# Kernel tuning notes

Hardware: AMD Instinct MI355X
Metric: run time of the kernel (lower is better)

## Reference

```python
"""One inference step of a 4-layer hybrid decoder trunk (prompt group + sample group, shared weights).

Even layers: one combined input projection whose columns are split between
  A) HGRN2 gated linear recurrence with state expansion (4 heads, key/forget dim 128, value dim 128), and
  B) Conformer convolution module (GLU -> causal depthwise conv width 31 -> LayerNorm over channels -> swish),
  outputs concatenated into one output projection.
Odd layers: C) LFM2-style short gated convolution y = W_out(B * conv3(C * (W_in x))).
Every mixer and the SwiGLU channel mixer use DeepNorm post-normalisation x <- LN(alpha*x + f(x)).

Inputs:
  x_prompt    (BATCH, SEQ, D_MODEL)
  x_sample    (DEC_BATCH, DEC_SEQ, D_MODEL)
  state_hgrn  (N_EVEN, DEC_BATCH, HGRN_HEADS, HGRN_DK, HGRN_DV)  recurrent matrix state after PAST_LEN tokens
  state_conf  (N_EVEN, DEC_BATCH, CONF_KERNEL-1, CONF_WIDTH)      last 30 GLU outputs (depthwise-conv inputs)
  state_sconv (N_ODD, DEC_BATCH, SC_KERNEL-1, SC_WIDTH)          last 2 gated inputs C*x of the short conv
  followed by the weights.
Output tuple:
  (y_prompt (BATCH, SEQ, D_MODEL),
   y_sample (DEC_BATCH, DEC_SEQ, D_MODEL),
   new_hgrn_prompt  (N_EVEN, BATCH, HGRN_HEADS, HGRN_DK, HGRN_DV),
   new_conf_prompt  (N_EVEN, BATCH, CONF_KERNEL-1, CONF_WIDTH),
   new_sconv_prompt (N_ODD, BATCH, SC_KERNEL-1, SC_WIDTH),
   new_hgrn_sample  (N_EVEN, DEC_BATCH, HGRN_HEADS, HGRN_DK, HGRN_DV),
   new_conf_sample  (N_EVEN, DEC_BATCH, CONF_KERNEL-1, CONF_WIDTH),
   new_sconv_sample (N_ODD, DEC_BATCH, SC_KERNEL-1, SC_WIDTH))
"""
import math
import jax, jax.numpy as jnp
from jax import lax

D_MODEL = 1024
BATCH = 8
SEQ = 2048
DEPTH = 4
DEC_BATCH = 128
DEC_SEQ = 1

N_EVEN = (DEPTH + 1) // 2
N_ODD = DEPTH // 2
HGRN_WIDTH = D_MODEL // 2
HGRN_EXPAND = 128
HGRN_HEADS = HGRN_WIDTH // HGRN_EXPAND
HGRN_DK = HGRN_EXPAND
HGRN_DV = HGRN_WIDTH // HGRN_HEADS
HGRN_CHUNK = 64
CONF_WIDTH = D_MODEL - HGRN_WIDTH
CONF_KERNEL = 31
SC_WIDTH = D_MODEL
SC_KERNEL = 3
D_FF = 256 * math.ceil(8 * D_MODEL / 3 / 256)
EVEN_IN = 4 * HGRN_WIDTH + 2 * CONF_WIDTH
ALPHA = (2 * DEPTH) ** 0.25
BETA = (8 * DEPTH) ** -0.25
LN_EPS = 1e-5
RMS_EPS = 1e-6


def _layernorm(x, w, b):
    xf = x.astype(jnp.float32)
    mu = jnp.mean(xf, axis=-1, keepdims=True)
    var = jnp.mean(jnp.square(xf - mu), axis=-1, keepdims=True)
    return ((xf - mu) * lax.rsqrt(var + LN_EPS) * w.astype(jnp.float32) + b.astype(jnp.float32)).astype(x.dtype)


def _causal_dwconv(u_ext, w):
    c = u_ext.shape[-1]
    return lax.conv_general_dilated(u_ext, w.astype(u_ext.dtype)[:, None, :], window_strides=(1,), padding='VALID',
                                    dimension_numbers=('NWC', 'WIO', 'NWC'), feature_group_count=c)


def _hgrn2_recurrence(q, k, v, g, s0):
    """S_t = diag(exp g_t) S_{t-1} + k_t v_t^T ; o_t = S_t^T q_t, evaluated chunkwise.
    q, k, g: (B, T, H, DK); v: (B, T, H, DV); s0: (B, H, DK, DV). Returns o (B,T,H,DV), S_T."""
    bsz, t_len, n_h = q.shape[:3]
    L = math.gcd(t_len, HGRN_CHUNK)
    n = t_len // L

    def to_chunks(a):
        return a.reshape(bsz, n, L, n_h, a.shape[-1]).transpose(1, 0, 3, 2, 4)

    tri = jnp.tril(jnp.ones((L, L), dtype=bool))

    def step(S, inp):
        qc, kc, vc, gc = inp
        b = jnp.cumsum(gc, axis=2)
        o = jnp.einsum('bhtk,bhkv->bhtv', qc * jnp.exp(b), S)
        diff = b[:, :, :, None, :] - b[:, :, None, :, :]
        decay = jnp.exp(jnp.where(tri[:, :, None], diff, -jnp.inf))
        scores = jnp.einsum('bhtk,bhsk,bhtsk->bhts', qc, kc, decay)
        o = o + jnp.einsum('bhts,bhsv->bhtv', scores, vc)
        b_last = b[:, :, -1:, :]
        S = jnp.exp(b_last[:, :, 0, :, None]) * S + jnp.einsum('bhsk,bhsv->bhkv', kc * jnp.exp(b_last - b), vc)
        return S, o

    s_final, o = lax.scan(step, s0.astype(jnp.float32), (to_chunks(q), to_chunks(k), to_chunks(v), to_chunks(g)))
    o = o.transpose(1, 0, 3, 2, 4).reshape(bsz, t_len, n_h, v.shape[-1])
    return o, s_final


def _even_mixer(x, s0, conf_buf, w_in, w_out, lb, gnorm_w, dw_w, dw_b, cln_w, cln_b):
    bsz, t_len, _ = x.shape
    f32 = jnp.float32
    p = x @ w_in
    hw = HGRN_WIDTH
    zq = p[..., 0:hw]
    zf = p[..., hw:2 * hw]
    vi = p[..., 2 * hw:3 * hw]
    zg = p[..., 3 * hw:4 * hw]
    ca = p[..., 4 * hw:4 * hw + CONF_WIDTH]
    cg = p[..., 4 * hw + CONF_WIDTH:]
    zf32 = zf.astype(f32)
    lb = lb.astype(f32)
    logf = jnp.logaddexp(jnp.log(lb), jnp.log1p(-lb) + jax.nn.log_sigmoid(zf32))
    kk = (1.0 - lb) * jax.nn.sigmoid(-zf32)
    qq = jax.nn.silu(zq.astype(f32)) * (HGRN_DK ** -0.5)
    shp_k = (bsz, t_len, HGRN_HEADS, HGRN_DK)
    o, s_new = _hgrn2_recurrence(qq.reshape(shp_k), kk.reshape(shp_k),
                                 vi.astype(f32).reshape(bsz, t_len, HGRN_HEADS, HGRN_DV),
                                 logf.reshape(shp_k), s0)
    o = o * lax.rsqrt(jnp.mean(jnp.square(o), axis=-1, keepdims=True) + RMS_EPS) * gnorm_w.astype(f32)
    o = o.reshape(bsz, t_len, HGRN_WIDTH) * jax.nn.silu(zg.astype(f32))
    u = ca * jax.nn.sigmoid(cg)
    u_ext = jnp.concatenate([conf_buf.astype(u.dtype), u], axis=1)
    c = _causal_dwconv(u_ext, dw_w) + dw_b
    c = jax.nn.silu(_layernorm(c, cln_w, cln_b))
    y = jnp.concatenate([o.astype(x.dtype), c.astype(x.dtype)], axis=-1) @ w_out
    return y, s_new.astype(s0.dtype), u_ext[:, -(CONF_KERNEL - 1):].astype(conf_buf.dtype)


def _odd_mixer(x, sc_buf, w_in, conv_w, w_out):
    p = x @ w_in
    bg = p[..., :SC_WIDTH]
    cg = p[..., SC_WIDTH:2 * SC_WIDTH]
    xv = p[..., 2 * SC_WIDTH:]
    z = cg * xv
    z_ext = jnp.concatenate([sc_buf.astype(z.dtype), z], axis=1)
    y = bg * _causal_dwconv(z_ext, conv_w)
    return y @ w_out, z_ext[:, -(SC_KERNEL - 1):].astype(sc_buf.dtype)


def _swiglu(x, w1, w3, w2):
    return (jax.nn.silu(x @ w1) * (x @ w3)) @ w2


def _trunk(x, s_hgrn, s_conf, s_sconv, lbs, w_in_even, w_out_even, hgrn_gnorm_w, conf_dw_w, conf_dw_b,
           conf_ln_w, conf_ln_b, sc_w_in, sc_conv_w, sc_w_out, ffn_w1, ffn_w3, ffn_w2,
           ln_mix_w, ln_mix_b, ln_ffn_w, ln_ffn_b):
    new_h, new_c, new_s = [], [], []
    for l in range(DEPTH):
        if l % 2 == 0:
            e = l // 2
            m, sh, cb = _even_mixer(x, s_hgrn[e], s_conf[e], w_in_even[e], w_out_even[e], lbs[e],
                                    hgrn_gnorm_w[e], conf_dw_w[e], conf_dw_b[e], conf_ln_w[e], conf_ln_b[e])
            new_h.append(sh)
            new_c.append(cb)
        else:
            o = l // 2
            m, sb = _odd_mixer(x, s_sconv[o], sc_w_in[o], sc_conv_w[o], sc_w_out[o])
            new_s.append(sb)
        x = _layernorm(ALPHA * x + m, ln_mix_w[l], ln_mix_b[l])
        x = _layernorm(ALPHA * x + _swiglu(x, ffn_w1[l], ffn_w3[l], ffn_w2[l]), ln_ffn_w[l], ln_ffn_b[l])
    return x, jnp.stack(new_h), jnp.stack(new_c), jnp.stack(new_s)


def setup_inputs(seed: int = 0) -> dict:
    key = jax.random.key(seed)
    ks = jax.random.split(key, 32)
    nrm = lambda k, shp, s: jax.random.normal(k, shp, jnp.float32) * s
    d = D_MODEL
    even_col_scale = jnp.concatenate([
        jnp.ones((2 * HGRN_WIDTH,)), jnp.full((HGRN_WIDTH,), BETA), jnp.ones((HGRN_WIDTH,)),
        jnp.full((CONF_WIDTH,), BETA), jnp.ones((CONF_WIDTH,))]).astype(jnp.float32)
    sc_col_scale = jnp.concatenate([jnp.ones((2 * SC_WIDTH,)), jnp.full((SC_WIDTH,), BETA)]).astype(jnp.float32)
    return {
        "x_prompt": nrm(ks[0], (BATCH, SEQ, d), 1.0),
        "x_sample": nrm(ks[1], (DEC_BATCH, DEC_SEQ, d), 1.0),
        "state_hgrn": nrm(ks[2], (N_EVEN, DEC_BATCH, HGRN_HEADS, HGRN_DK, HGRN_DV), 0.3),
        "state_conf": nrm(ks[3], (N_EVEN, DEC_BATCH, CONF_KERNEL - 1, CONF_WIDTH), 0.5),
        "state_sconv": nrm(ks[4], (N_ODD, DEC_BATCH, SC_KERNEL - 1, SC_WIDTH), 0.5),
        "w_in_even": nrm(ks[5], (N_EVEN, d, EVEN_IN), d ** -0.5) * even_col_scale,
        "w_out_even": nrm(ks[6], (N_EVEN, HGRN_WIDTH + CONF_WIDTH, d), (HGRN_WIDTH + CONF_WIDTH) ** -0.5 * BETA),
        "hgrn_lb_logits": nrm(ks[7], (N_EVEN, HGRN_WIDTH), 0.1),
        "hgrn_gnorm_w": 1.0 + nrm(ks[8], (N_EVEN, HGRN_DV), 0.05),
        "conf_dw_w": nrm(ks[9], (N_EVEN, CONF_KERNEL, CONF_WIDTH), CONF_KERNEL ** -0.5),
        "conf_dw_b": nrm(ks[10], (N_EVEN, CONF_WIDTH), 0.02),
        "conf_ln_w": 1.0 + nrm(ks[11], (N_EVEN, CONF_WIDTH), 0.05),
        "conf_ln_b": nrm(ks[12], (N_EVEN, CONF_WIDTH), 0.02),
        "sc_w_in": nrm(ks[13], (N_ODD, d, 3 * SC_WIDTH), d ** -0.5) * sc_col_scale,
        "sc_conv_w": nrm(ks[14], (N_ODD, SC_KERNEL, SC_WIDTH), SC_KERNEL ** -0.5),
        "sc_w_out": nrm(ks[15], (N_ODD, SC_WIDTH, d), SC_WIDTH ** -0.5 * BETA),
        "ffn_w1": nrm(ks[16], (DEPTH, d, D_FF), d ** -0.5),
        "ffn_w3": nrm(ks[17], (DEPTH, d, D_FF), d ** -0.5 * BETA),
        "ffn_w2": nrm(ks[18], (DEPTH, D_FF, d), D_FF ** -0.5 * BETA),
        "ln_mix_w": 1.0 + nrm(ks[19], (DEPTH, d), 0.05),
        "ln_mix_b": nrm(ks[20], (DEPTH, d), 0.02),
        "ln_ffn_w": 1.0 + nrm(ks[21], (DEPTH, d), 0.05),
        "ln_ffn_b": nrm(ks[22], (DEPTH, d), 0.02),
    }


def reference(x_prompt, x_sample, state_hgrn, state_conf, state_sconv, w_in_even, w_out_even, hgrn_lb_logits,
              hgrn_gnorm_w, conf_dw_w, conf_dw_b, conf_ln_w, conf_ln_b, sc_w_in, sc_conv_w, sc_w_out,
              ffn_w1, ffn_w3, ffn_w2, ln_mix_w, ln_mix_b, ln_ffn_w, ln_ffn_b):
    lbs = jnp.cumsum(jax.nn.softmax(hgrn_lb_logits.astype(jnp.float32), axis=0), axis=0)
    lbs = lbs - lbs[0:1]
    weights = (w_in_even, w_out_even, hgrn_gnorm_w, conf_dw_w, conf_dw_b, conf_ln_w, conf_ln_b,
               sc_w_in, sc_conv_w, sc_w_out, ffn_w1, ffn_w3, ffn_w2, ln_mix_w, ln_mix_b, ln_ffn_w, ln_ffn_b)
    zh = jnp.zeros((N_EVEN, BATCH, HGRN_HEADS, HGRN_DK, HGRN_DV), state_hgrn.dtype)
    zc = jnp.zeros((N_EVEN, BATCH, CONF_KERNEL - 1, CONF_WIDTH), state_conf.dtype)
    zs = jnp.zeros((N_ODD, BATCH, SC_KERNEL - 1, SC_WIDTH), state_sconv.dtype)
    y_prompt, h_p, c_p, s_p = _trunk(x_prompt, zh, zc, zs, lbs, *weights)
    y_sample, h_s, c_s, s_s = _trunk(x_sample, state_hgrn, state_conf, state_sconv, lbs, *weights)
    return (y_prompt, y_sample, h_p, c_p, s_p, h_s, c_s, s_s)
```

## Files before the change

kernel.hip:

```cpp
#include <hip/hip_runtime.h>
#include <cstdio>
#include <cstdint>
__device__ __forceinline__ int lane_id_now() { int l; asm volatile("v_mbcnt_lo_u32_b32 %0, -1, 0\n\tv_mbcnt_hi_u32_b32 %0, -1, %0" : "=v"(l)); return l; }
namespace pg8 {
#define PG8_LAS __attribute__((address_space(3)))
typedef unsigned short bf16_t;
typedef short bf16x8 __attribute__((ext_vector_type(8)));
typedef float f32x4 __attribute__((ext_vector_type(4)));
typedef unsigned u32x4 __attribute__((ext_vector_type(4)));
constexpr int BM = 256, BK = 64, HALF = 128, HTB = HALF * BK * 2  , STAGE_BYTES = 8 * HTB, NXCD = 8, WGM = 8;

__host__ __device__ __forceinline__ int lds_byte(int r, int c) { const int st = (r >> 4) * 2 + (c >> 5), rr = r & 15, cc = c & 31, ob = rr * 64 + cc * 2; return st * 1024 + (ob ^ (((ob >> 9) & 1) << 5)); }
__host__ __device__ __forceinline__ void stage_rc(int b, int& R, int& C) { const int st = b / 1024, sb = b % 1024, swz = sb ^ (((sb >> 9) & 1) << 5); R = (st >> 1) * 16 + swz / 64; C = (st & 1) * 32 + (swz % 64) / 2; }
__host__ __device__ __forceinline__ int perm32(int rho) { const int n = rho >> 4, i = rho & 15; return 8 * (i >> 2) + 4 * n + (i & 3); }

struct Unit { int pm, pn; };
struct Gemm { const bf16_t* A; const bf16_t* Bt; int M, N, K; };

struct StaticOrder {
    int nM, nN, nwg, G, c;
    __host__ __device__ void init(int M, int N, int G_, int c_) { nM = M / BM; nN = N / BM; nwg = nM * nN; G = G_; c = c_; }
    __host__ __device__ bool next(int i, Unit& u) const {
        const long L = (long)i * G + c; if (L >= nwg) return false;
        int wgid = (int)L; { const int q = nwg / NXCD, r = nwg % NXCD, xcd = wgid % NXCD, off = wgid / NXCD; wgid = (xcd < r ? xcd * (q + 1) : r * (q + 1) + (xcd - r) * q) + off; }
        const int nig = WGM * nN, gid = wgid / nig, fm = gid * WGM, gsz = (nM - fm) < WGM ? (nM - fm) : WGM;
        u.pm = fm + ((wgid % nig) % gsz); u.pn = (wgid % nig) / gsz; return true;
    }
    __device__ __forceinline__ void a_ready(const Unit&) const {}
    __device__ __forceinline__ void done(const Unit&) const {}
};

__device__ __forceinline__ unsigned cvt_pk_bf16(float lo, float hi) { unsigned r; asm volatile("v_cvt_pk_bf16_f32 %0, %1, %2" : "=v"(r) : "v"(lo), "v"(hi)); return r; }
typedef float f32x2 __attribute__((ext_vector_type(2)));
#define EPI_RETIRE() __builtin_amdgcn_s_waitcnt(0x0F70)
constexpr int MP_ = 16384, NSMP_ = 128;
constexpr float LN_EPS_ = 1e-5f, ALPHA_ = 1.6817928305074292f;
__device__ __forceinline__ float bf_lo(unsigned w) { return __uint_as_float(w << 16); }
__device__ __forceinline__ float bf_hi(unsigned w) { return __uint_as_float(w & 0xffff0000u); }
__device__ __forceinline__ float fsig(float x) { return __builtin_amdgcn_rcpf(1.f + __expf(-x)); }
__device__ __forceinline__ float fsilu(float x) { return x * fsig(x); }
__device__ __forceinline__ f32x4 vsig(const f32x4& x) { const f32x4 t = x * -1.4426950408889634f; f32x4 e;
#pragma unroll
    for (int j = 0; j < 4; ++j) e[j] = __builtin_amdgcn_exp2f(t[j]);
    e = e + 1.f; f32x4 r;
#pragma unroll
    for (int j = 0; j < 4; ++j) r[j] = __builtin_amdgcn_rcpf(e[j]);
    return r; }
__device__ __forceinline__ f32x4 vsilu(const f32x4& x) { return x * vsig(x); }
__device__ __forceinline__ f32x4 vlogf_gate(const f32x4& lb, const f32x4& x) { const f32x4 y = (1.f - lb) * vsig(x) + lb; f32x4 r;
#pragma unroll
    for (int j = 0; j < 4; ++j) r[j] = fmaxf(__builtin_amdgcn_logf(y[j]) * 0.6931471805599453f, -60.f);
    return r; }
struct LnIn { const float* stats; const float* c1; const float* c2; };
__device__ __forceinline__ void ln_row(const float* stats, int row, float& rA, float& rB) {
    const f32x2 s = *(const f32x2*)(stats + 2 * (size_t)row);
    const float mu = s.x * (1.f / 1024.f), var = fmaxf(s.y * (1.f / 1024.f) - mu * mu, 0.f);
    rA = __builtin_amdgcn_rsqf(var + LN_EPS_); rB = -rA * mu;
}
constexpr int EPV_OFF = 132096, EPV_BYTES = 4096;
__device__ __forceinline__ void glds4_asm(const void* gsrc, unsigned lds_dst) { unsigned keep;
    asm volatile("s_mov_b32 %0, m0\n\ts_mov_b32 m0, %2\n\ts_nop 0\n\tglobal_load_lds_dword %1, off\n\ts_mov_b32 m0, %0" : "=&s"(keep) : "v"(gsrc), "s"(lds_dst) : "memory"); }
template <class Epi> __device__ __forceinline__ void epi_prefetch(const Epi& E, int pm, int pn, unsigned ev_wave, int tid) {
    glds4_asm(E.pf_stats() + (size_t)pm * 512 + tid, ev_wave);
    glds4_asm((tid < 256 ? E.pf_c1() : E.pf_c2() - 256) + pn * 256 + tid, ev_wave + 2048u);
}
__device__ __forceinline__ void ln_row_lds(const PG8_LAS unsigned char* ev, int rl, float& rA, float& rB) {
    const f32x2 s = *(const PG8_LAS f32x2*)(ev + rl * 8);
    const float mu = s.x * (1.f / 1024.f), var = fmaxf(s.y * (1.f / 1024.f) - mu * mu, 0.f);
    rA = __builtin_amdgcn_rsqf(var + LN_EPS_); rB = -rA * mu;
}
#define EPV_K(dst1, dst2) do { _Pragma("unroll") for (int bj = 0; bj < 2; ++bj) _Pragma("unroll") for (int n = 0; n < 2; ++n) { \
        dst1[bj][n] = *(const PG8_LAS f32x4*)(ev + 2048 + (wc * 32 + 8 * fq + bj * HALF + 4 * n) * 4); dst2[bj][n] = *(const PG8_LAS f32x4*)(ev + 3072 + (wc * 32 + 8 * fq + bj * HALF + 4 * n) * 4); } } while (0)
__device__ __forceinline__ void ln_rows8(const float* stats, int row0, float (&rA)[8], float (&rB)[8]) {
    f32x2 sv[8];
#pragma unroll
    for (int q = 0; q < 8; ++q) sv[q] = *(const f32x2*)(stats + 2 * (size_t)(row0 + (q >> 2) * HALF + (q & 3) * 16));
#pragma unroll
    for (int q = 0; q < 8; ++q) { const float mu = sv[q].x * (1.f / 1024.f), var = fmaxf(sv[q].y * (1.f / 1024.f) - mu * mu, 0.f); rA[q] = __builtin_amdgcn_rsqf(var + LN_EPS_); rB[q] = -rA[q] * mu; }
}
__device__ __forceinline__ void ln_rows4(const float* stats, int rowh, float (&rA)[4], float (&rB)[4]) {
    f32x2 sv[4];
#pragma unroll
    for (int q = 0; q < 4; ++q) sv[q] = *(const f32x2*)(stats + 2 * (size_t)(rowh + q * 16));
#pragma unroll
    for (int q = 0; q < 4; ++q) { const float mu = sv[q].x * (1.f / 1024.f), var = fmaxf(sv[q].y * (1.f / 1024.f) - mu * mu, 0.f); rA[q] = __builtin_amdgcn_rsqf(var + LN_EPS_); rB[q] = -rA[q] * mu; }
}
__device__ __forceinline__ u32x4 pack8(const f32x4& v0, const f32x4& v1) { u32x4 w; w.x = cvt_pk_bf16(v0[0], v0[1]); w.y = cvt_pk_bf16(v0[2], v0[3]); w.z = cvt_pk_bf16(v1[0], v1[1]); w.w = cvt_pk_bf16(v1[2], v1[3]); return w; }

struct EpiEvenIn {
    static constexpr bool PERM = true, AFTER_DRAIN = false;
    __device__ __forceinline__ const float* pf_stats() const { return ln.stats; } __device__ __forceinline__ const float* pf_c1() const { return ln.c1; } __device__ __forceinline__ const float* pf_c2() const { return ln.c2; }
    LnIn ln; bf16_t* PB; const float* lb; float* newc_p; float* newc_s;
    __device__ __forceinline__ void operator()(const f32x4 (&acc)[2][2][4][2], const Unit& u, int wr, int wc, int fr, int fq, int rowmask, const PG8_LAS unsigned char* ev) const {
        const int pn = u.pn, row0 = u.pm * BM + wr * 64 + fr, gcol0 = pn * BM + wc * 32 + 8 * fq;
        f32x4 k1[2][2], k2[2][2]; EPV_K(k1, k2);
        const int rl0 = wr * 64 + fr;
        if (pn < 8) {
            const int type = pn >> 1;
#define EVEN_ROWS(FN) do { _Pragma("unroll") for (int ai = 0; ai < 2; ++ai) { \
                _Pragma("unroll") for (int m = 0; m < 4; ++m) { if (!((rowmask >> (ai * 4 + m)) & 1)) continue; const int row = row0 + ai * HALF + m * 16; float rA, rB; ln_row_lds(ev, rl0 + ai * HALF + m * 16, rA, rB); \
                    bf16_t* rowp = PB + (size_t)row * 2560 + gcol0; \
                    _Pragma("unroll") for (int bj = 0; bj < 2; ++bj) { f32x4 v[2]; \
                        _Pragma("unroll") for (int n = 0; n < 2; ++n) { const f32x4 xv = acc[ai][bj][m][n] * rA + (k1[bj][n] * rB + k2[bj][n]); v[n] = FN; } \
                        *(u32x4*)(rowp + bj * HALF) = pack8(v[0], v[1]); } } } } while (0)
            if (type == 0) EVEN_ROWS(vsilu(xv) * 0.08838834764831845f);
            else if (type == 1) { f32x4 lbv[2][2];
#pragma unroll
                for (int bj = 0; bj < 2; ++bj)
#pragma unroll
                    for (int n = 0; n < 2; ++n) lbv[bj][n] = *(const f32x4*)(lb + (gcol0 - 512) + bj * HALF + 4 * n);
                EVEN_ROWS(vlogf_gate(lbv[bj][n], xv)); }
            else if (type == 2) EVEN_ROWS(xv);
            else EVEN_ROWS(vsilu(xv));
#undef EVEN_ROWS
        } else {
            const int oc = (pn - 8) * 128 + wc * 32 + 8 * fq;
#pragma unroll
            for (int ai = 0; ai < 2; ++ai) {
#pragma unroll
                for (int m = 0; m < 4; ++m) { if (!((rowmask >> (ai * 4 + m)) & 1)) continue; const int row = row0 + ai * HALF + m * 16; float rA, rB; ln_row_lds(ev, wr * 64 + fr + ai * HALF + m * 16, rA, rB);
                    f32x4 v[2];
#pragma unroll
                    for (int n = 0; n < 2; ++n) { const f32x4 a = acc[ai][0][m][n] * rA + (k1[0][n] * rB + k2[0][n]), g = acc[ai][1][m][n] * rA + (k1[1][n] * rB + k2[1][n]);
                        v[n] = a * vsig(g); }
                    *(u32x4*)(PB + (size_t)row * 2560 + 2048 + oc) = pack8(v[0], v[1]);
                    if (row < MP_) { const int t = row & 2047; if (t >= 2018) { float* p = newc_p + ((size_t)(row >> 11) * 30 + (t - 2018)) * 512 + oc; *(f32x4*)p = v[0]; *(f32x4*)(p + 4) = v[1]; } }
                    else if (row < MP_ + NSMP_) { float* p = newc_s + ((size_t)(row - MP_) * 30 + 29) * 512 + oc; *(f32x4*)p = v[0]; *(f32x4*)(p + 4) = v[1]; } } }
        }
    }
};
struct EpiOddIn {
    static constexpr bool PERM = true, AFTER_DRAIN = false;
    __device__ __forceinline__ const float* pf_stats() const { return ln.stats; } __device__ __forceinline__ const float* pf_c1() const { return ln.c1; } __device__ __forceinline__ const float* pf_c2() const { return ln.c2; }
    LnIn ln; bf16_t* BGZ; float* news_p; float* news_s;
    __device__ __forceinline__ void operator()(const f32x4 (&acc)[2][2][4][2], const Unit& u, int wr, int wc, int fr, int fq, int rowmask, const PG8_LAS unsigned char* ev) const {
        const int pn = u.pn, row0 = u.pm * BM + wr * 64 + fr, gcol0 = pn * BM + wc * 32 + 8 * fq;
        f32x4 k1[2][2], k2[2][2]; EPV_K(k1, k2);
        const int rl0 = wr * 64 + fr;
        if (pn < 4) {
#pragma unroll
            for (int ai = 0; ai < 2; ++ai) {
#pragma unroll
                for (int m = 0; m < 4; ++m) { if (!((rowmask >> (ai * 4 + m)) & 1)) continue; const int row = row0 + ai * HALF + m * 16; float rA, rB; ln_row_lds(ev, wr * 64 + fr + ai * HALF + m * 16, rA, rB);
                    bf16_t* rowp = BGZ + (size_t)row * 2048 + gcol0;
#pragma unroll
                    for (int bj = 0; bj < 2; ++bj) { const f32x4 v0 = acc[ai][bj][m][0] * rA + (k1[bj][0] * rB + k2[bj][0]), v1 = acc[ai][bj][m][1] * rA + (k1[bj][1] * rB + k2[bj][1]);
                        *(u32x4*)(rowp + bj * HALF) = pack8(v0, v1); } } }
        } else {
            const int oc = (pn - 4) * 128 + wc * 32 + 8 * fq;
#pragma unroll
            for (int ai = 0; ai < 2; ++ai) {
#pragma unroll
                for (int m = 0; m < 4; ++m) { if (!((rowmask >> (ai * 4 + m)) & 1)) continue; const int row = row0 + ai * HALF + m * 16; float rA, rB; ln_row_lds(ev, wr * 64 + fr + ai * HALF + m * 16, rA, rB);
                    f32x4 v[2];
#pragma unroll
                    for (int n = 0; n < 2; ++n) { const f32x4 a = acc[ai][0][m][n] * rA + (k1[0][n] * rB + k2[0][n]), g = acc[ai][1][m][n] * rA + (k1[1][n] * rB + k2[1][n]); v[n] = a * g; }
                    *(u32x4*)(BGZ + (size_t)row * 2048 + 1024 + oc) = pack8(v[0], v[1]);
                    if (row < MP_) { const int t = row & 2047; if (t >= 2046) { float* p = news_p + ((size_t)(row >> 11) * 2 + (t - 2046)) * 1024 + oc; *(f32x4*)p = v[0]; *(f32x4*)(p + 4) = v[1]; } }
                    else if (row < MP_ + NSMP_) { float* p = news_s + ((size_t)(row - MP_) * 2 + 1) * 1024 + oc; *(f32x4*)p = v[0]; *(f32x4*)(p + 4) = v[1]; } } }
        }
    }
};
struct EpiUp {
    static constexpr bool PERM = true, AFTER_DRAIN = false;
    __device__ __forceinline__ const float* pf_stats() const { return ln.stats; } __device__ __forceinline__ const float* pf_c1() const { return ln.c1; } __device__ __forceinline__ const float* pf_c2() const { return ln.c2; }
    LnIn ln; bf16_t* H;
    __device__ __forceinline__ void operator()(const f32x4 (&acc)[2][2][4][2], const Unit& u, int wr, int wc, int fr, int fq, int rowmask, const PG8_LAS unsigned char* ev) const {
        const int pn = u.pn, row0 = u.pm * BM + wr * 64 + fr, gcol0 = pn * BM + wc * 32 + 8 * fq, oc = pn * 128 + wc * 32 + 8 * fq;
        f32x4 k1[2][2], k2[2][2]; EPV_K(k1, k2);
        const int rl0 = wr * 64 + fr;
#pragma unroll
        for (int ai = 0; ai < 2; ++ai)
#pragma unroll
            for (int m = 0; m < 4; ++m) { if (!((rowmask >> (ai * 4 + m)) & 1)) continue; const int row = row0 + ai * HALF + m * 16; float rA, rB; ln_row_lds(ev, rl0 + ai * HALF + m * 16, rA, rB);
                f32x4 v[2];
#pragma unroll
                for (int n = 0; n < 2; ++n) { const f32x4 a = acc[ai][0][m][n] * rA + (k1[0][n] * rB + k2[0][n]), g = acc[ai][1][m][n] * rA + (k1[1][n] * rB + k2[1][n]);
                    v[n] = vsilu(a) * g; }
                *(u32x4*)(H + (size_t)row * 2816 + oc) = pack8(v[0], v[1]); }
    }
};
template <bool F32OUT> struct EpiRes {
    static constexpr bool PERM = true, AFTER_DRAIN = false;
    __device__ __forceinline__ const float* pf_stats() const { return stats_res; } __device__ __forceinline__ const float* pf_c1() const { return w_res; } __device__ __forceinline__ const float* pf_c2() const { return b_res; }
    const bf16_t* Zres; const float* stats_res; const float* w_res; const float* b_res; bf16_t* Zout; float* Fout; float* stats_out;
    __device__ __forceinline__ void operator()(const f32x4 (&acc)[2][2][4][2], const Unit& u, int wr, int wc, int fr, int fq, int rowmask, const PG8_LAS unsigned char* ev) const {
        const int row0 = u.pm * BM + wr * 64 + fr, gcol0 = u.pn * BM + wc * 32 + 8 * fq;
        const unsigned zoff0 = (unsigned)(row0 * 1024 + gcol0) * 2u;
        u32x4 zpre[2][4][2];
#pragma unroll
        for (int ai = 0; ai < 2; ++ai)
#pragma unroll
            for (int m = 0; m < 4; ++m)
#pragma unroll
                for (int bj = 0; bj < 2; ++bj) zpre[ai][m][bj] = ((rowmask >> (ai * 4 + m)) & 1) ? *(const u32x4*)((const char*)Zres + (zoff0 + (unsigned)((ai * HALF + m * 16) * 2048 + bj * HALF * 2))) : (u32x4){0u, 0u, 0u, 0u};
#pragma unroll
        for (int ai = 0; ai < 2; ++ai) {
#pragma unroll
            for (int m = 0; m < 4; ++m) { if (!((rowmask >> (ai * 4 + m)) & 1)) continue; const int row = row0 + ai * HALF + m * 16; float rA, rB; ln_row_lds(ev, wr * 64 + fr + ai * HALF + m * 16, rA, rB);
                float s = 0.f, q = 0.f;
#pragma unroll
                for (int bj = 0; bj < 2; ++bj) { const u32x4 zr = zpre[ai][m][bj];
                    f32x4 x0 = {bf_lo(zr.x), bf_hi(zr.x), bf_lo(zr.y), bf_hi(zr.y)}, x1 = {bf_lo(zr.z), bf_hi(zr.z), bf_lo(zr.w), bf_hi(zr.w)};
                    const PG8_LAS f32x4* kp = (const PG8_LAS f32x4*)(ev + 2048 + (wc * 32 + 8 * fq + bj * HALF) * 4);
                    f32x4 z0 = ((x0 * rA + rB) * kp[0] + kp[64]) * ALPHA_ + acc[ai][bj][m][0], z1 = ((x1 * rA + rB) * kp[1] + kp[65]) * ALPHA_ + acc[ai][bj][m][1];
                    if (F32OUT) { if (row < MP_ + NSMP_) { float* p = Fout + (size_t)row * 1024 + gcol0 + bj * HALF; *(f32x4*)p = z0; *(f32x4*)(p + 4) = z1; } }
                    else { const u32x4 w = pack8(z0, z1); *(u32x4*)(Zout + (size_t)row * 1024 + gcol0 + bj * HALF) = w;
                        z0 = (f32x4){bf_lo(w.x), bf_hi(w.x), bf_lo(w.y), bf_hi(w.y)}; z1 = (f32x4){bf_lo(w.z), bf_hi(w.z), bf_lo(w.w), bf_hi(w.w)}; }
                    s += (z0[0] + z0[1]) + (z0[2] + z0[3]) + (z1[0] + z1[1]) + (z1[2] + z1[3]);
                    q += (z0[0] * z0[0] + z0[1] * z0[1]) + (z0[2] * z0[2] + z0[3] * z0[3]) + (z1[0] * z1[0] + z1[1] * z1[1]) + (z1[2] * z1[2] + z1[3] * z1[3]); }
                s += __shfl_xor(s, 16); s += __shfl_xor(s, 32); q += __shfl_xor(q, 16); q += __shfl_xor(q, 32);
                if (fq == 0) { atomicAdd(stats_out + 2 * (size_t)row, s); atomicAdd(stats_out + 2 * (size_t)row + 1, q); } } }
        EPI_RETIRE();
    }
};

template <class Epi, int RT = 4>
__device__ __forceinline__ void mini_gemm(PG8_LAS unsigned char* lds, const bf16_t* A, const bf16_t* Bt, int K, const Epi& E, int mu, int wave_u) {
    int tid_ = wave_u * 64 + lane_id_now(); asm volatile("" : "+v"(tid_));
    const int tid = tid_, w = __builtin_amdgcn_readfirstlane(tid >> 6), lane = tid & 63, li = lane & 15, lq = lane >> 4;
    constexpr int RB = RT == 4 ? 1 : 2, NT = RT * 4;
    const int rsel = mu & ((1 << RB) - 1), wc = (mu >> RB) & 3, j = mu >> (RB + 2);
    const int kslice = K >> 3, nks = kslice >> 5;
    epi_prefetch(E, MP_ / BM, j, (unsigned)__builtin_amdgcn_readfirstlane((int)((unsigned)(size_t)lds + (unsigned)EPV_OFF + (unsigned)w * 256u)), tid);
    const bf16_t* ap = A + (size_t)(MP_ + 16 * RT * rsel + li) * K + w * kslice + 8 * lq;
    const bf16_t* bp = Bt + (size_t)(256 * j + 32 * wc + li) * K + w * kslice + 8 * lq;
    f32x4 acc[RT][4];
#pragma unroll
    for (int a = 0; a < RT; ++a)
#pragma unroll
        for (int b = 0; b < 4; ++b) acc[a][b] = (f32x4){0.f, 0.f, 0.f, 0.f};
#pragma unroll 1
    for (int ks0 = 0; ks0 < nks; ks0 += 4) {
        bf16x8 af[4][RT], bfr[4][4];
#pragma unroll
        for (int i = 0; i < 4; ++i) if (ks0 + i < nks) {
#pragma unroll
            for (int x = 0; x < 4; ++x) { if (x < RT) af[i][x] = *(const bf16x8*)(ap + (size_t)(16 * x) * K + 32 * (ks0 + i)); bfr[i][x] = *(const bf16x8*)(bp + (size_t)(128 * (x >> 1) + 16 * (x & 1)) * K + 32 * (ks0 + i)); } }
#pragma unroll
        for (int i = 0; i < 4; ++i) if (ks0 + i < nks) {
#pragma unroll
            for (int mt = 0; mt < RT; ++mt)
#pragma unroll
                for (int nt = 0; nt < 4; ++nt) acc[mt][nt] = __builtin_amdgcn_mfma_f32_16x16x32_bf16(bfr[i][nt], af[i][mt], acc[mt][nt], 0, 0, 0); }
    }
    PG8_LAS f32x4* PART = (PG8_LAS f32x4*)lds;
#pragma unroll
    for (int mt = 0; mt < RT; ++mt)
#pragma unroll
        for (int nt = 0; nt < 4; ++nt) PART[(w * NT + 4 * mt + nt) * 64 + lane] = acc[mt][nt];
    asm volatile("s_waitcnt vmcnt(0) lgkmcnt(0)" ::: "memory"); __builtin_amdgcn_s_barrier(); asm volatile("" ::: "memory");
    {
#pragma unroll
        for (int x = 0; x < NT / 8; ++x) { const int tl = (NT / 8) * w + x; f32x4 s0 = PART[tl * 64 + lane];
#pragma unroll
            for (int q = 1; q < 8; ++q) s0 += PART[(q * NT + tl) * 64 + lane];
            PART[tl * 64 + lane] = s0; } }
    asm volatile("s_waitcnt lgkmcnt(0)" ::: "memory"); __builtin_amdgcn_s_barrier(); asm volatile("" ::: "memory");
    if (w < RT) {
        const int fr = li, fq = lq;
        f32x4 big[2][2][4][2];
#pragma unroll
        for (int m = 0; m < 4; ++m)
#pragma unroll
            for (int bj = 0; bj < 2; ++bj)
#pragma unroll
                for (int n = 0; n < 2; ++n) { big[0][bj][m][n] = m < RT ? PART[(4 * m + 2 * bj + (fq >> 1)) * 64 + (2 * (fq & 1) + n) * 16 + fr] : (f32x4){0.f, 0.f, 0.f, 0.f}; big[1][bj][m][n] = (f32x4){0.f, 0.f, 0.f, 0.f}; }
        Unit u; u.pm = MP_ / BM; u.pn = j;
        if constexpr (RT == 4) E(big, u, rsel, wc, fr, fq, 1 << w, lds + EPV_OFF); else E(big, u, rsel >> 1, wc, fr + 32 * (rsel & 1), fq, 1 << w, lds + EPV_OFF);
    }
    asm volatile("s_waitcnt lgkmcnt(0)" ::: "memory"); __builtin_amdgcn_s_barrier(); asm volatile("" ::: "memory");
}
__device__ __forceinline__ void glds16_m(const void* gsrc, unsigned lds_dst) { unsigned keep;
    asm volatile("s_mov_b32 %0, m0\n\ts_mov_b32 m0, %2\n\ts_nop 0\n\tglobal_load_lds_dwordx4 %1, off\n\ts_mov_b32 m0, %0" : "=&s"(keep) : "v"(gsrc), "s"(lds_dst) : "memory"); }
template <class Epi>
__device__ __forceinline__ void mini_ring(PG8_LAS unsigned char* lds, const bf16_t* A, const bf16_t* Bt, int K, const Epi& E, int mu, int wave_u) {
    constexpr int NS = 8, PD = 6, SLOT = 128 * 128;
    int tid_ = wave_u * 64 + lane_id_now(); asm volatile("" : "+v"(tid_));
    const int tid = tid_, w = __builtin_amdgcn_readfirstlane(tid >> 6), lane = tid & 63, fr = lane & 15, fq = lane >> 4;
    const int rsel = mu & 1, wc = (mu >> 1) & 3, j = mu >> 3, nchunk = K >> 6;
    epi_prefetch(E, MP_ / BM, j, (unsigned)__builtin_amdgcn_readfirstlane((int)((unsigned)(size_t)lds + (unsigned)EPV_OFF + (unsigned)w * 256u)), tid);
    const char* src[2];
#pragma unroll
    for (int i = 0; i < 2; ++i) { const int P = tid + 512 * i, row = P >> 3, q = (P & 7) ^ (row & 7);
        const bf16_t* rp = row < 64 ? A + (size_t)(MP_ + 64 * rsel + row) * K : Bt + (size_t)(256 * j + 128 * ((row - 64) >> 5) + 32 * wc + perm32((row - 64) & 31)) * K;
        src[i] = (const char*)rp + 16 * q; }
    const unsigned ldw = (unsigned)__builtin_amdgcn_readfirstlane((int)((unsigned)(size_t)lds + (unsigned)w * 1024u));
#define MR_ISSUE(c) do { const unsigned sb_ = ldw + (unsigned)(((c) & (NS - 1)) * SLOT); glds16_m(src[0] + (size_t)(c) * 128, sb_); glds16_m(src[1] + (size_t)(c) * 128, sb_ + 8192u); } while (0)
#pragma unroll
    for (int c = 0; c < PD; ++c) MR_ISSUE(c);
    f32x4 acc[2][2];
#pragma unroll
    for (int b = 0; b < 2; ++b)
#pragma unroll
        for (int n = 0; n < 2; ++n) acc[b][n] = (f32x4){0.f, 0.f, 0.f, 0.f};
    const int x0 = ((fq) ^ (fr & 7)) * 16, x1 = ((4 + fq) ^ (fr & 7)) * 16;
    const int aoff = (16 * (w & 3) + fr) * 128;
#define MR_CONSUME(c) do { if (w < 4) { const PG8_LAS unsigned char* sp = lds + ((c) & (NS - 1)) * SLOT; \
            const bf16x8 a0 = *(const PG8_LAS bf16x8*)(sp + aoff + x0), a1 = *(const PG8_LAS bf16x8*)(sp + aoff + x1); \
            _Pragma("unroll") for (int b = 0; b < 2; ++b) _Pragma("unroll") for (int n = 0; n < 2; ++n) { const int boff = (64 + 32 * b + 16 * n + fr) * 128; \
                const bf16x8 b0 = *(const PG8_LAS bf16x8*)(sp + boff + x0), b1 = *(const PG8_LAS bf16x8*)(sp + boff + x1); \
                acc[b][n] = __builtin_amdgcn_mfma_f32_16x16x32_bf16(b0, a0, acc[b][n], 0, 0, 0); \
                acc[b][n] = __builtin_amdgcn_mfma_f32_16x16x32_bf16(b1, a1, acc[b][n], 0, 0, 0); } \
            asm volatile("s_waitcnt lgkmcnt(0)" ::: "memory"); } } while (0)
    const int nmain = nchunk - PD;
#pragma unroll 1
    for (int c = 0; c < nmain; ++c) {
        MR_ISSUE(c + PD);
        asm volatile("s_waitcnt vmcnt(12)" ::: "memory"); __builtin_amdgcn_s_barrier(); asm volatile("" ::: "memory");
        MR_CONSUME(c);
    }
    asm volatile("s_waitcnt vmcnt(10)" ::: "memory"); __builtin_amdgcn_s_barrier(); asm volatile("" ::: "memory"); MR_CONSUME(nmain);
    asm volatile("s_waitcnt vmcnt(8)" ::: "memory"); __builtin_amdgcn_s_barrier(); asm volatile("" ::: "memory"); MR_CONSUME(nmain + 1);
    asm volatile("s_waitcnt vmcnt(6)" ::: "memory"); __builtin_amdgcn_s_barrier(); asm volatile("" ::: "memory"); MR_CONSUME(nmain + 2);
    asm volatile("s_waitcnt vmcnt(4)" ::: "memory"); __builtin_amdgcn_s_barrier(); asm volatile("" ::: "memory"); MR_CONSUME(nmain + 3);
    asm volatile("s_waitcnt vmcnt(2)" ::: "memory"); __builtin_amdgcn_s_barrier(); asm volatile("" ::: "memory"); MR_CONSUME(nmain + 4);
    asm volatile("s_waitcnt vmcnt(0)" ::: "memory"); __builtin_amdgcn_s_barrier(); asm volatile("" ::: "memory"); MR_CONSUME(nmain + 5);
#undef MR_CONSUME
#undef MR_ISSUE
    asm volatile("s_waitcnt vmcnt(0) lgkmcnt(0)" ::: "memory"); __builtin_amdgcn_s_barrier(); asm volatile("" ::: "memory");
    if (w < 4) {
        f32x4 big[2][2][4][2];
#pragma unroll
        for (int m = 0; m < 4; ++m)
#pragma unroll
            for (int bj = 0; bj < 2; ++bj)
#pragma unroll
                for (int n = 0; n < 2; ++n) { big[0][bj][m][n] = acc[bj][n]; big[1][bj][m][n] = (f32x4){0.f, 0.f, 0.f, 0.f}; }
        Unit u; u.pm = MP_ / BM; u.pn = j;
        E(big, u, rsel, wc, fr, fq, 1 << w, lds + EPV_OFF);
    }
    asm volatile("s_waitcnt lgkmcnt(0)" ::: "memory"); __builtin_amdgcn_s_barrier(); asm volatile("" ::: "memory");
}
__device__ __forceinline__ void glds16_asm(const void* gsrc, unsigned lds_dst) { unsigned keep;
    asm volatile("s_mov_b32 %0, m0\n\ts_mov_b32 m0, %2\n\ts_nop 0\n\tglobal_load_lds_dwordx4 %1, off\n\ts_mov_b32 m0, %0" : "=&s"(keep) : "v"(gsrc), "s"(lds_dst) : "memory"); }
typedef float f32x2_z __attribute__((ext_vector_type(2)));
__device__ __forceinline__ f32x4 zero4_pk() { f32x2_z a, b; asm volatile("v_pk_mov_b32 %0, 0, 0" : "=v"(a)); asm volatile("v_pk_mov_b32 %0, 0, 0" : "=v"(b)); return (f32x4){a.x, a.y, b.x, b.y}; }
template <class Epi, class Sched, bool ALIGN_EPI = false, bool SP2 = false>
__device__ __forceinline__ void gemm_phase(PG8_LAS unsigned char* lds, const Gemm g, const Sched& S, const Epi& E, int wave_u) {
    int tid_ = wave_u * 64 + lane_id_now(); asm volatile("" : "+v"(tid_));
    const int tid = tid_, wid = __builtin_amdgcn_readfirstlane(tid >> 6), lane = tid & 63, wr = wid >> 2, wc = wid & 3, fr = lane & 15, fq = lane >> 4;
    const int K = g.K, nt = K / BK;
    unsigned voffA[2], voffB[2];
#pragma unroll
    for (int i = 0; i < 2; ++i) { int R, C; stage_rc(tid * 16 + i * 8192, R, C); const int Rb = Epi::PERM ? ((R & ~31) + perm32(R & 31)) : R;
        voffA[i] = (unsigned)(R * K + C) * 2u; voffB[i] = (unsigned)(Rb * K + C) * 2u; }
    const size_t kstep = (size_t)(BK * 2);
    const size_t hstep = (size_t)HALF * K * 2;
    const size_t tstep = 2 * hstep;
    const unsigned ldsw = (unsigned)wid * 1024u;
    const unsigned ldsb = (unsigned)__builtin_amdgcn_readfirstlane((int)((unsigned)(size_t)lds + ldsw));
    const int aoff = lds_byte(wr * 64 + fr, fq * 8), boff = lds_byte(wc * 32 + fr, fq * 8);
#define PG8_SA(b, h) (((b) * 2 + (h)) * HTB)
#define PG8_SB(b, h) ((4 + (b) * 2 + (h)) * HTB)
#define PG8_STAGE(bufoff, gbase, voff) do { _Pragma("unroll") for (int _i = 0; _i < 2; ++_i) \
        glds16_asm((const char*)(gbase) + (voff)[_i], ldsb + (unsigned)((bufoff) + _i * 8192)); } while (0)
#define PG8_LDA(dst, b, h) do { _Pragma("unroll") for (int m = 0; m < 4; ++m) _Pragma("unroll") for (int k = 0; k < 2; ++k) dst[m][k] = *(const PG8_LAS bf16x8*)(lds + PG8_SA(b, h) + aoff + m * 2048 + k * 1024); } while (0)
#define PG8_LDB(dst, b, h) do { _Pragma("unroll") for (int n = 0; n < 2; ++n) _Pragma("unroll") for (int k = 0; k < 2; ++k) dst[n][k] = *(const PG8_LAS bf16x8*)(lds + PG8_SB(b, h) + boff + n * 2048 + k * 1024); } while (0)
#define PG8_MMA(ai, bj, At, Bt) do { __builtin_amdgcn_s_setprio(1); _Pragma("unroll") for (int m = 0; m < 4; ++m) _Pragma("unroll") for (int n = 0; n < 2; ++n) _Pragma("unroll") for (int k = 0; k < 2; ++k) \
        acc[ai][bj][m][n] = __builtin_amdgcn_mfma_f32_16x16x32_bf16(Bt[n][k], At[m][k], acc[ai][bj][m][n], 0, 0, 0); __builtin_amdgcn_s_setprio(0); } while (0)
#define PG8_WAIT_V(n) asm volatile("s_waitcnt vmcnt(" #n ")" ::: "memory")
#define PG8_WAIT_L(n) asm volatile("s_waitcnt lgkmcnt(" #n ")" ::: "memory")
#define PG8_BAR __builtin_amdgcn_s_barrier()
#define PG8_SCHED __builtin_amdgcn_sched_barrier(0)
    const unsigned evb = (unsigned)__builtin_amdgcn_readfirstlane((int)((unsigned)(size_t)lds + (unsigned)EPV_OFF + (unsigned)wid * 256u));
    Unit cur, nxt; int ui = 0;
    if (!S.next(0, cur)) return;
    f32x4 acc[2][2][4][2];
#pragma unroll
    for (int a = 0; a < 2; ++a)
#pragma unroll
        for (int b = 0; b < 2; ++b)
#pragma unroll
            for (int m = 0; m < 4; ++m)
#pragma unroll
                for (int n = 0; n < 2; ++n) acc[a][b][m][n] = zero4_pk();
    bf16x8 At[4][2], B0[2][2], B1[2][2];
    const char* cA = (const char*)g.A + (size_t)cur.pm * tstep; const char* cB = (const char*)g.Bt + (size_t)cur.pn * tstep;
    S.a_ready(cur);
    epi_prefetch(E, cur.pm, cur.pn, evb, tid);
    if constexpr (SP2) {
        PG8_STAGE(PG8_SB(0, 0), cB, voffB); PG8_STAGE(PG8_SB(0, 1), cB + hstep, voffB); PG8_STAGE(PG8_SA(0, 0), cA, voffA); PG8_STAGE(PG8_SA(0, 1), cA + hstep, voffA);
        if (wr == 1) PG8_BAR;
        PG8_WAIT_V(2); PG8_BAR;
        PG8_STAGE(PG8_SB(1, 0), cB + kstep, voffB); PG8_STAGE(PG8_SA(1, 0), cA + kstep, voffA); PG8_STAGE(PG8_SB(1, 1), cB + hstep + kstep, voffB);
        PG8_WAIT_V(6); PG8_BAR;
    } else {
        PG8_STAGE(PG8_SB(0, 0), cB, voffB); PG8_STAGE(PG8_SA(0, 0), cA, voffA); PG8_STAGE(PG8_SB(0, 1), cB + hstep, voffB); PG8_STAGE(PG8_SA(0, 1), cA + hstep, voffA);
        if (wr == 1) PG8_BAR;
        PG8_WAIT_V(4); PG8_BAR;
        PG8_STAGE(PG8_SB(1, 0), cB + kstep, voffB); PG8_STAGE(PG8_SA(1, 0), cA + kstep, voffA); PG8_STAGE(PG8_SB(1, 1), cB + hstep + kstep, voffB);
        PG8_WAIT_V(6); PG8_BAR;
    }
    for (;;) {
        const bool has_next = S.next(ui + 1, nxt);
        const char* nA = has_next ? (const char*)g.A + (size_t)nxt.pm * tstep : cA; const char* nB = has_next ? (const char*)g.Bt + (size_t)nxt.pn * tstep : cB;
        for (int t = 0; t < nt; t += 2) {
            const bool last = (t == nt - 2);
            const char* a1 = cA + (size_t)(t + 1) * kstep;
            const char* a2 = last ? nA : cA + (size_t)(t + 2) * kstep; const char* b2 = last ? nB : cB + (size_t)(t + 2) * kstep;
            const char* a3 = a2 + kstep; const char* b3 = b2 + kstep;
            if (last && has_next) { S.a_ready(nxt); epi_prefetch(E, nxt.pm, nxt.pn, evb + (unsigned)(((ui + 1) & 1) * EPV_BYTES), tid); }
            if constexpr (SP2) {
            PG8_LDB(B0, 0, 0); PG8_LDB(B1, 0, 1); PG8_SCHED; PG8_LDA(At, 0, 0); PG8_STAGE(PG8_SA(1, 1), a1 + hstep, voffA);
            PG8_WAIT_V(8); PG8_WAIT_L(0); PG8_BAR; PG8_MMA(0, 0, At, B0); PG8_MMA(0, 1, At, B1); PG8_BAR; PG8_SCHED;
            PG8_LDA(At, 0, 1); PG8_STAGE(PG8_SB(0, 0), b2, voffB); PG8_STAGE(PG8_SB(0, 1), b2 + hstep, voffB); PG8_STAGE(PG8_SA(0, 0), a2, voffA);
            PG8_WAIT_V(8); PG8_WAIT_L(0); PG8_BAR; PG8_MMA(1, 0, At, B0); PG8_MMA(1, 1, At, B1); PG8_BAR; PG8_SCHED;
            PG8_LDB(B0, 1, 0); PG8_LDB(B1, 1, 1); PG8_SCHED; PG8_LDA(At, 1, 0); PG8_STAGE(PG8_SA(0, 1), a2 + hstep, voffA);
            PG8_WAIT_V(8); PG8_WAIT_L(0); PG8_BAR; PG8_MMA(0, 0, At, B0); PG8_MMA(0, 1, At, B1); PG8_BAR; PG8_SCHED;
            PG8_LDA(At, 1, 1); PG8_STAGE(PG8_SB(1, 0), b3, voffB); PG8_STAGE(PG8_SB(1, 1), b3 + hstep, voffB); PG8_STAGE(PG8_SA(1, 0), a3, voffA);
            PG8_WAIT_V(8); PG8_WAIT_L(0); PG8_BAR; PG8_MMA(1, 0, At, B0); PG8_MMA(1, 1, At, B1); PG8_BAR; PG8_SCHED;
            } else {
            PG8_LDB(B0, 0, 0); PG8_SCHED; PG8_LDA(At, 0, 0); PG8_STAGE(PG8_SA(1, 1), a1 + hstep, voffA);
            PG8_WAIT_L(8); PG8_BAR; PG8_WAIT_L(0); PG8_MMA(0, 0, At, B0); PG8_BAR; PG8_SCHED;
            PG8_LDB(B1, 0, 1); PG8_STAGE(PG8_SB(0, 0), b2, voffB);
            PG8_BAR; PG8_WAIT_L(0); PG8_MMA(0, 1, At, B1); PG8_BAR;
            PG8_LDA(At, 0, 1); PG8_STAGE(PG8_SA(0, 0), a2, voffA);
            PG8_BAR; PG8_WAIT_L(0); PG8_MMA(1, 0, At, B0); PG8_BAR; PG8_SCHED;
            PG8_STAGE(PG8_SB(0, 1), b2 + hstep, voffB);
            PG8_WAIT_V(6); PG8_BAR; PG8_MMA(1, 1, At, B1); PG8_BAR;
            PG8_LDB(B0, 1, 0); PG8_SCHED; PG8_LDA(At, 1, 0); PG8_STAGE(PG8_SA(0, 1), a2 + hstep, voffA);
            PG8_WAIT_L(8); PG8_BAR; PG8_WAIT_L(0); PG8_MMA(0, 0, At, B0); PG8_BAR; PG8_SCHED;
            PG8_LDB(B1, 1, 1); PG8_STAGE(PG8_SB(1, 0), b3, voffB);
            PG8_BAR; PG8_WAIT_L(0); PG8_MMA(0, 1, At, B1); PG8_BAR;
            PG8_LDA(At, 1, 1); PG8_STAGE(PG8_SA(1, 0), a3, voffA);
            PG8_BAR; PG8_WAIT_L(0); PG8_MMA(1, 0, At, B0); PG8_BAR; PG8_SCHED;
            PG8_STAGE(PG8_SB(1, 1), b3 + hstep, voffB);
            PG8_WAIT_V(6); PG8_BAR; PG8_MMA(1, 1, At, B1); PG8_BAR;
            }
        }
        if constexpr (ALIGN_EPI) { if (wr == 0) PG8_BAR; }
        if constexpr (!Epi::AFTER_DRAIN) { E(acc, cur, wr, wc, fr, fq, 0xFF, lds + EPV_OFF + (ui & 1) * EPV_BYTES); S.done(cur); }
        if (!has_next) break;
#pragma unroll
        for (int a = 0; a < 2; ++a)
#pragma unroll
            for (int b = 0; b < 2; ++b)
#pragma unroll
                for (int m = 0; m < 4; ++m)
#pragma unroll
                    for (int n = 0; n < 2; ++n) acc[a][b][m][n] = zero4_pk();
        cur = nxt; cA = nA; cB = nB; ++ui;
        if constexpr (ALIGN_EPI) { if (wr == 1) PG8_BAR; }
    }
    PG8_WAIT_V(0);
    if constexpr (!ALIGN_EPI) { if (wr == 0) PG8_BAR; }
    PG8_BAR;
    if constexpr (Epi::AFTER_DRAIN) { E.fused(acc, cur, wr, wc, fr, fq, lds, wid, lane); S.done(cur); }
#undef PG8_SA
#undef PG8_SB
#undef PG8_STAGE
#undef PG8_LDA
#undef PG8_LDB
#undef PG8_MMA
#undef PG8_WAIT_V
#undef PG8_WAIT_L
#undef PG8_BAR
#undef PG8_SCHED
}
}

constexpr int NWAVES = 8;
constexpr int D = 1024, NB = 8, SEQ = 2048, DEC = 128, MP = NB * SEQ, MT = MP + DEC, MTP = 16640  ;
constexpr int HW = 512, NH = 4, DK = 128, DV = 128, CW = 512, CK = 31, DFF = 2816, EIN = 3072, NUP = 2 * DFF;
constexpr float LN_EPS = 1e-5f, RMS_EPS = 1e-6f;
constexpr size_t MiB = 1u << 20;
constexpr size_t WS_CTL = 0, CTL_ZERO_BYTES = 4 * MiB;
constexpr size_t WS_ZEROS = 512 * 1024;
constexpr size_t WS_STATS = 1 * MiB, STATS_BYTES = (size_t)MTP * 8;
constexpr size_t WS_SMALL = 3 * MiB;
constexpr size_t WS_STATS0 = WS_SMALL, WS_ONES = WS_SMALL + 256 * 1024, WS_LBS = WS_ONES + 4096, WS_CVEC = WS_SMALL + 512 * 1024;
constexpr size_t CVEC_LAYER = (size_t)(EIN + NUP) * 2;
constexpr size_t WS_W = 4 * MiB, W_LAYER = 49 * MiB / 2;
constexpr size_t W_IN = 0, W_OUT = 6 * MiB, W_13 = 8 * MiB, W_2 = 19 * MiB;
constexpr size_t WS_ZA = 102 * MiB, WS_ZB = 135 * MiB, WS_A2 = 168 * MiB, WS_PH = 201 * MiB, WS_TMP = 291 * MiB, WS_END = 324 * MiB;
static_assert(WS_STATS + 8 * STATS_BYTES <= WS_SMALL && WS_CVEC + 4 * CVEC_LAYER * 4 <= WS_W && WS_W + 4 * W_LAYER <= WS_ZA && WS_ZA + (size_t)MTP * D * 2 <= WS_ZB && WS_ZB + (size_t)MTP * D * 2 <= WS_A2 &&
              WS_A2 + (size_t)MTP * D * 2 <= WS_PH && WS_PH + (size_t)MTP * DFF * 2 <= WS_TMP && WS_TMP + (size_t)MTP * HW * 4 <= WS_END, "d_ws map");
constexpr int CW_TMO = 0, CW_CODE = 1, CW_BAR = 4096, CW_SCTR = 160 * 1024;
constexpr int RING_OFF = 0, RING_BYTES = 131072, LDSCTL_OFF = RING_BYTES, MISC_OFF = LDSCTL_OFF + 320, LDS_BYTES = 147456;
static_assert(pg8::EPV_OFF >= MISC_OFF + 256 && pg8::EPV_OFF + 2 * pg8::EPV_BYTES <= LDS_BYTES, "epilogue-vector buffers live above the ring and the barrier words");
#define GAS __attribute__((address_space(1)))
#define LAS __attribute__((address_space(3)))
typedef unsigned short bf16;
typedef unsigned v4u __attribute__((ext_vector_type(4)));
typedef unsigned v2u __attribute__((ext_vector_type(2)));
typedef float f32x4 __attribute__((ext_vector_type(4)));
typedef GAS unsigned gu32;
#define RLX_AGENT __ATOMIC_RELAXED, __HIP_MEMORY_SCOPE_AGENT
#define LDS_WAIT() asm volatile("s_waitcnt lgkmcnt(0)" ::: "memory")
#define VM_WAIT() asm volatile("s_waitcnt vmcnt(0)" ::: "memory")
typedef float f32x2_cv __attribute__((ext_vector_type(2)));
typedef __bf16 bf16x2_cv __attribute__((ext_vector_type(2)));
__device__ __forceinline__ unsigned pk2(float lo, float hi) { const f32x2_cv v = {lo, hi}; const bf16x2_cv b = __builtin_convertvector(v, bf16x2_cv); return __builtin_bit_cast(unsigned, b); }
__device__ __forceinline__ unsigned f2bf(float f) { return pk2(f, 0.f) & 0xffffu; }
__device__ __forceinline__ float bfr(float f) { return __uint_as_float(f2bf(f) << 16); }
__device__ __forceinline__ float b2f(bf16 b) { return __uint_as_float((unsigned)b << 16); }
#define XB_TMO      128
#define XB_XCNT(j)  (256  + 64 * (j))
#define XB_XSUB(j)  (1280 + 64 * (j))
#define XB_XGEN(j)  (2304 + 64 * (j))
#define XB_TOP      3328
#define XB_TOPGEN   3392
#define XCD_BAR_WORDS 3456
#define XB_SPIN_CAP (1u << 18)

__device__ __forceinline__ unsigned xb_ld(unsigned* p)              { return __hip_atomic_load(p, __ATOMIC_RELAXED, __HIP_MEMORY_SCOPE_AGENT); }
__device__ __forceinline__ unsigned xb_add(unsigned* p, unsigned v) { return __hip_atomic_fetch_add(p, v, __ATOMIC_RELAXED, __HIP_MEMORY_SCOPE_AGENT); }
__device__ __forceinline__ unsigned xb_xcc_id() { return (unsigned)__builtin_amdgcn_s_getreg((3 << 11) | 20) & 0xFu; }
#define XB_SPIN(cond, bar) do { unsigned _sp = 0; while (cond) { __builtin_amdgcn_s_sleep(1); \
    if ((++_sp & 255u) == 0u) { if (xb_ld(&(bar)[XB_TMO])) break; if (_sp > XB_SPIN_CAP) { atomicAdd(&(bar)[XB_TMO], 1u); break; } } } } while (0)

struct XcdBarrier {
    unsigned* bar; unsigned x;
    volatile LAS unsigned* st;
};

__device__ __forceinline__ XcdBarrier xcd_barrier_post(unsigned* bar, volatile LAS unsigned* st) {
    XcdBarrier b; b.bar = bar; b.x = xb_xcc_id(); b.st = st;
    if (threadIdx.x == 0) (void)xb_add(&bar[XB_XCNT(b.x)], 1u);
    return b;
}
__device__ __forceinline__ void xcd_barrier_complete(unsigned* bar, unsigned x, unsigned& nloc, unsigned& nx) {
    const unsigned G = gridDim.x * gridDim.y * gridDim.z;
    unsigned sum, cnt, mine, sp = 0u;
    for (;;) {
        sum = 0u; cnt = 0u; mine = 0u;
#pragma unroll
        for (unsigned j = 0; j < 16; ++j) { const unsigned c = xb_ld(&bar[XB_XCNT(j)]); sum += c; cnt += (c > 0u) ? 1u : 0u; mine = (j == x) ? c : mine; }
        if (sum == G) break;
        __builtin_amdgcn_s_sleep(1);
        if ((++sp & 255u) == 0u) { if (xb_ld(&bar[XB_TMO])) break; if (sp > XB_SPIN_CAP) { atomicAdd(&bar[XB_TMO], 1u); break; } }
    }
    nloc = mine > 0u ? mine : 1u; nx = cnt > 0u ? cnt : 1u;
}

__device__ __forceinline__ void xcd_barrier(const XcdBarrier& b) {
    asm volatile("s_waitcnt vmcnt(0)" ::: "memory");
    __syncthreads();
    if (threadIdx.x == 0) {
        unsigned* bar = b.bar;
        __builtin_amdgcn_s_waitcnt(0);
        unsigned nloc = b.st[0], nx = b.st[1];
        if (nloc == 0u) { xcd_barrier_complete(bar, b.x, nloc, nx); b.st[0] = nloc; b.st[1] = nx; }
        const unsigned old = xb_add(&bar[XB_XSUB(b.x)], 1u);
        const unsigned gen = old / nloc;
        if (old + 1u == (gen + 1u) * nloc) {
            __builtin_amdgcn_fence(__ATOMIC_RELEASE, "agent");
            asm volatile("buffer_inv sc1" ::: "memory");
            asm volatile("s_waitcnt vmcnt(0)" ::: "memory");
            const unsigned og = xb_add(&bar[XB_TOP], 1u);
            const unsigned tg = og / nx;
            if (og + 1u == (tg + 1u) * nx) {
#pragma unroll
                for (unsigned j = 0; j < 16; ++j) (void)xb_add(&bar[XB_XGEN(j)], 1u);
            } else XB_SPIN(xb_ld(&bar[XB_XGEN(b.x)]) == gen, bar);
            __builtin_amdgcn_fence(__ATOMIC_ACQUIRE, "workgroup");
            asm volatile("s_waitcnt vmcnt(0)" ::: "memory");
        } else {
            asm volatile("buffer_inv sc1" ::: "memory");
            XB_SPIN(xb_ld(&bar[XB_XGEN(b.x)]) == gen, bar);
            __builtin_amdgcn_fence(__ATOMIC_ACQUIRE, "workgroup");
            asm volatile("s_waitcnt vmcnt(0)" ::: "memory");
        }
    }
    __syncthreads();
}
struct Args { const float* in[23]; float* out; unsigned char* ws; int ph_lo, ph_hi, li, pad; };
struct Frame { LAS unsigned char* lds; int tid, lane, wave, vcu, G; };
__device__ __forceinline__ Frame phase_frame(const Frame& F0) { Frame F = F0; int t = F0.wave * 64 + lane_id_now(); asm volatile("" : "+v"(t)); F.tid = t; F.lane = t & 63; F.wave = F0.wave; return F; }

struct PItem { const float* W; int N, K; const float* g; const float* be; bf16* WT; int drow0, k0, n0; float* c1; float* c2; };
__device__ __forceinline__ void p0_item_load(const PItem& it, int lane, f32x4 (&v)[8]) {
#pragma unroll
    for (int i = 0; i < 8; ++i) v[i] = *(const GAS f32x4*)(it.W + (size_t)(it.k0 + 8 * i + (lane >> 3)) * it.N + it.n0 + 4 * (lane & 7));
}
__device__ __forceinline__ void p0_item_process(const PItem& it, int lane, const f32x4 (&v)[8], LAS float* scr) {
    LAS float* gl = scr + 64 * 36 + 32; LAS float* bl = gl + 64;
#define SCR_ROW(r) ((r) * 36 + 4 * ((r) >> 3))
#pragma unroll
    for (int i = 0; i < 8; ++i) *(LAS f32x4*)(scr + SCR_ROW(8 * i + (lane >> 3)) + 4 * (lane & 7)) = v[i];
    gl[lane] = it.g ? it.g[it.k0 + lane] : 1.f; bl[lane] = it.be ? it.be[it.k0 + lane] : 0.f;
    LDS_WAIT(); asm volatile("" ::: "memory");
    if (it.c1) { const int n = lane & 31, kh = lane >> 5; float s1 = 0.f, s2 = 0.f;
#pragma unroll 8
        for (int kk = 0; kk < 32; ++kk) { const int k = 32 * kh + kk; const float x = scr[SCR_ROW(k) + n]; s1 += bfr(gl[k] * x); s2 += bl[k] * x; }
        s1 += __shfl_xor(s1, 32); s2 += __shfl_xor(s2, 32);
        if (lane < 32) { atomicAdd(it.c1 + it.drow0 + n, s1); if (it.be) atomicAdd(it.c2 + it.drow0 + n, s2); } }
    const int c = lane & 7;
    const f32x4 g0 = *(const LAS f32x4*)(gl + 8 * c), g1 = *(const LAS f32x4*)(gl + 8 * c + 4);
#pragma unroll
    for (int j = 0; j < 4; ++j) { const int n = (lane >> 3) + 8 * j; const LAS float* sp = scr + SCR_ROW(8 * c) + n;
        v4u o; o.x = pk2(sp[0 * 36] * g0[0], sp[1 * 36] * g0[1]); o.y = pk2(sp[2 * 36] * g0[2], sp[3 * 36] * g0[3]); o.z = pk2(sp[4 * 36] * g1[0], sp[5 * 36] * g1[1]); o.w = pk2(sp[6 * 36] * g1[2], sp[7 * 36] * g1[3]);
        *(GAS v4u*)(it.WT + (size_t)(it.drow0 + n) * it.K + it.k0 + 8 * c) = o; }
    LDS_WAIT(); asm volatile("" ::: "memory");
}
__device__ __forceinline__ int in_src_col(int j, int odd) {
    const int jt = j >> 8, jo = j & 255, nplain = odd ? 4 : 8;
    if (jt < nplain) return j;
    const int i = jt - nplain, first = odd ? 1024 : 2048, second = odd ? 2048 : 2560;
    return (jo < 128) ? first + 128 * i + jo : second + 128 * i + (jo - 128);
}
__device__ __forceinline__ int in_dst_row(int n, int odd) {
    const int first = odd ? 1024 : 2048, second = odd ? 2048 : 2560;
    if (n < first) return n;
    if (n < second) { const int i = (n - first) >> 7, o = (n - first) & 127; return first + 256 * i + o; }
    const int i = (n - second) >> 7, o = (n - second) & 127; return first + 256 * i + 128 + o;
}
__device__ __forceinline__ PItem p0_decode(const Args& a, int it) {
    constexpr int I_IN = 16 * 96, I_OUT = 16 * 32, I_W1 = 16 * 88, I_W2 = 44 * 32, I_LAYER = I_IN + I_OUT + 2 * I_W1 + I_W2;
    const int l = it / I_LAYER, e = l >> 1, odd = l & 1; int r = it % I_LAYER;
    unsigned char* wl = a.ws + WS_W + (size_t)l * W_LAYER; float* cv = (float*)(a.ws + WS_CVEC) + (size_t)l * CVEC_LAYER;
    PItem p;
    if (r < I_IN) { const int kb = r / 96, nb = r % 96; p.W = (odd ? a.in[13] : a.in[5]) + (size_t)e * D * EIN; p.N = EIN; p.K = D; p.g = l > 0 ? a.in[21] + (size_t)(l - 1) * D : nullptr; p.be = l > 0 ? a.in[22] + (size_t)(l - 1) * D : nullptr;
        p.WT = (bf16*)(wl + W_IN); p.drow0 = in_dst_row(32 * nb, odd); p.k0 = 64 * kb; p.n0 = 32 * nb; p.c1 = cv; p.c2 = cv + EIN; return p; } r -= I_IN;
    if (r < I_OUT) { const int kb = r / 32, nb = r % 32; p.W = (odd ? a.in[15] : a.in[6]) + (size_t)e * D * D; p.N = D; p.K = D; p.g = nullptr; p.be = nullptr;
        p.WT = (bf16*)(wl + W_OUT); p.drow0 = 32 * nb; p.k0 = 64 * kb; p.n0 = 32 * nb; p.c1 = nullptr; p.c2 = nullptr; return p; } r -= I_OUT;
    if (r < 2 * I_W1) { const int second = r >= I_W1; if (second) r -= I_W1; const int kb = r / 88, nb = r % 88, n0 = 32 * nb; p.W = (second ? a.in[17] : a.in[16]) + (size_t)l * D * DFF; p.N = DFF; p.K = D;
        p.g = a.in[19] + (size_t)l * D; p.be = a.in[20] + (size_t)l * D; p.WT = (bf16*)(wl + W_13); p.drow0 = 256 * (n0 >> 7) + (second ? 128 : 0) + (n0 & 127); p.k0 = 64 * kb; p.n0 = n0; p.c1 = cv + 2 * EIN; p.c2 = cv + 2 * EIN + NUP; return p; } r -= 2 * I_W1;
    { const int kb = r / 32, nb = r % 32; p.W = a.in[18] + (size_t)l * DFF * D; p.N = D; p.K = DFF; p.g = nullptr; p.be = nullptr; p.WT = (bf16*)(wl + W_2); p.drow0 = 32 * nb; p.k0 = 64 * kb; p.n0 = 32 * nb; p.c1 = nullptr; p.c2 = nullptr; return p; }
}
__device__ __forceinline__ void p0_convert(const Frame& F, const Args& a, int it_lo, int it_hi, int widx, int nw, LAS float* scr) {
    const int it0 = it_lo + widx, itend = it_hi;
    if (it0 < itend) {
        PItem cur = p0_decode(a, it0); f32x4 vc[8]; p0_item_load(cur, F.lane, vc);
        for (int it = it0; it < itend; it += nw) {
            const bool more = it + nw < itend;
            PItem nxt = cur; f32x4 vn[8];
            if (more) { nxt = p0_decode(a, it + nw); p0_item_load(nxt, F.lane, vn); }
            p0_item_process(cur, F.lane, vc, scr);
            if (more) { cur = nxt;
#pragma unroll
                for (int i = 0; i < 8; ++i) vc[i] = vn[i]; }
        }
    }
}
constexpr int P_ILAYER = 16 * 96 + 16 * 32 + 2 * 16 * 88 + 44 * 32, P_IIN = 16 * 96, P_IW2 = 44 * 32;
__device__ __forceinline__ void p_convert_tail(const Frame& F0, const Args& a, int it_lo, int it_hi, int wg_idx, int n_wgs) {
    const Frame F = phase_frame(F0);
    p0_convert(F, a, it_lo, it_hi, wg_idx * NWAVES + F.wave, n_wgs * NWAVES, (LAS float*)(F.lds + RING_OFF + F.wave * 16384));
}
__device__ __forceinline__ void p_state_copies_tail(const Frame& F0, const Args& a, int wg_idx, int n_wgs) {
    const Frame F = phase_frame(F0);
    const size_t gt = ((size_t)wg_idx * NWAVES + F.wave) * 64 + F.lane, NGT = (size_t)n_wgs * NWAVES * 64;
    float* o_cs = a.out + (size_t)MT * D + (size_t)2 * NB * NH * DK * DV + (size_t)2 * NB * 30 * CW + (size_t)2 * NB * 2 * D + (size_t)2 * DEC * NH * DK * DV;
    float* o_ss = o_cs + (size_t)2 * DEC * 30 * CW;
    constexpr size_t NC = (size_t)2 * DEC * 29 * (CW / 4);
    for (size_t i0 = gt; i0 < NC; i0 += 4 * NGT) { f32x4 t[4];
#pragma unroll
        for (int q = 0; q < 4; ++q) { const size_t i = i0 + q * NGT; if (i < NC) { const size_t c4 = i % (CW / 4), r = i / (CW / 4), ii = r % 29, eb = r / 29; t[q] = *(const f32x4*)(a.in[3] + (eb * 30 + ii + 1) * CW + c4 * 4); } }
#pragma unroll
        for (int q = 0; q < 4; ++q) { const size_t i = i0 + q * NGT; if (i < NC) { const size_t c4 = i % (CW / 4), r = i / (CW / 4), ii = r % 29, eb = r / 29; *(f32x4*)(o_cs + (eb * 30 + ii) * CW + c4 * 4) = t[q]; } } }
    for (size_t i = gt; i < (size_t)2 * DEC * (D / 4); i += NGT) { const size_t c4 = i % (D / 4), eb = i / (D / 4);
        *(f32x4*)(o_ss + (eb * 2 + 0) * D + c4 * 4) = *(const f32x4*)(a.in[4] + (eb * 2 + 1) * D + c4 * 4); }
}
__device__ __forceinline__ void p0_prologue(const Frame& F0, const Args& a) {
    const Frame F = phase_frame(F0);
    unsigned char* ws = a.ws;
    LAS float* scr = (LAS float*)(F.lds + RING_OFF + F.wave * 16384);
    const int gw = F.vcu * NWAVES + F.wave, NGW = F.G * NWAVES;
    p0_convert(F, a, 0, 16 * 96, gw, NGW, scr);
    for (int m0 = gw; m0 < MTP; m0 += 4 * NGW) {
        f32x4 v[4][4];
#pragma unroll
        for (int q = 0; q < 4; ++q) { const int m = m0 + q * NGW;
            if (m < MT) { const GAS f32x4* xr = (const GAS f32x4*)(m < MP ? a.in[0] + (size_t)m * D : a.in[1] + (size_t)(m - MP) * D) + F.lane;
#pragma unroll
                for (int j = 0; j < 4; ++j) v[q][j] = xr[64 * j]; }
            else {
#pragma unroll
                for (int j = 0; j < 4; ++j) v[q][j] = (f32x4){0.f, 0.f, 0.f, 0.f}; } }
#pragma unroll
        for (int q = 0; q < 4; ++q) { const int m = m0 + q * NGW;
            if (m < MTP) { GAS unsigned long long* o8 = (GAS unsigned long long*)((bf16*)(ws + WS_ZA) + (size_t)m * D) + F.lane;
#pragma unroll
                for (int j = 0; j < 4; ++j) o8[64 * j] = (unsigned long long)pk2(v[q][j].x, v[q][j].y) | ((unsigned long long)pk2(v[q][j].z, v[q][j].w) << 32); } }
    }
    const size_t gt = (size_t)gw * 64 + F.lane, NGT = (size_t)NGW * 64;
    for (size_t i = gt; i < (size_t)MTP; i += NGT) { float* s0 = (float*)(ws + WS_STATS0) + 2 * i; s0[0] = 0.f; s0[1] = 1024.f * (1.f - LN_EPS); }
    for (size_t i = gt; i < 1024; i += NGT) { ((float*)(ws + WS_ONES))[i] = 1.f;
        const int c = (int)i & 511; const float l0 = a.in[7][c], l1 = a.in[7][HW + c], mx = fmaxf(l0, l1), e0 = expf(l0 - mx), e1 = expf(l1 - mx);
        ((float*)(ws + WS_LBS))[i] = (i < 512) ? 0.f : e1 / (e0 + e1); }
}
__device__ __forceinline__ void sample_publish(const Frame& F0, unsigned* ctr, unsigned n) {
    if (F0.wave == 0 && lane_id_now() == 0) {
        __builtin_amdgcn_fence(__ATOMIC_RELEASE, "agent");
        asm volatile("s_waitcnt vmcnt(0)" ::: "memory");
        (void)__hip_atomic_fetch_add(ctr, n, __ATOMIC_RELAXED, __HIP_MEMORY_SCOPE_AGENT);
    }
}
__device__ __forceinline__ void sample_wait(const Frame& F0, unsigned* ctr, unsigned want) {
    if (F0.wave == 0 && lane_id_now() == 0) {
        unsigned sp = 0u;
        while (__hip_atomic_load(ctr, __ATOMIC_RELAXED, __HIP_MEMORY_SCOPE_AGENT) < want) { __builtin_amdgcn_s_sleep(2); if (++sp > (1u << 20)) break; }
        __builtin_amdgcn_fence(__ATOMIC_ACQUIRE, "agent");
        asm volatile("s_waitcnt vmcnt(0)" ::: "memory");
    }
    __syncthreads();
}
__device__ __forceinline__ void p_final_ln(const Frame& F0, const Args& a) {
    const Frame F = phase_frame(F0);
    const int gw = F.vcu * NWAVES + F.wave, NGW = F.G * NWAVES;
    const float* st = (const float*)(a.ws + WS_STATS + 7 * STATS_BYTES); const float* w = a.in[21] + 3 * D; const float* b = a.in[22] + 3 * D;
    f32x4 wv[4], bv[4];
#pragma unroll
    for (int j = 0; j < 4; ++j) { wv[j] = *((const f32x4*)w + 64 * j + F.lane); bv[j] = *((const f32x4*)b + 64 * j + F.lane); }
    const bf16* Z = (const bf16*)(a.ws + WS_ZA);
    for (int m0 = gw; m0 < MT; m0 += 8 * NGW) {
        v2u v[8][4]; float rA[8], rB[8];
#pragma unroll
        for (int q = 0; q < 8; ++q) { const int m = m0 + q * NGW < MT ? m0 + q * NGW : MT - 1; pg8::ln_row(st, m, rA[q], rB[q]);
            const GAS v2u* xr = (const GAS v2u*)(Z + (size_t)m * D) + F.lane;
#pragma unroll
            for (int j = 0; j < 4; ++j) v[q][j] = xr[64 * j]; }
#pragma unroll
        for (int q = 0; q < 8; ++q) { const int m = m0 + q * NGW; if (m < MT) { GAS f32x4* xr = (GAS f32x4*)(a.out + (size_t)m * D) + F.lane;
#pragma unroll
            for (int j = 0; j < 4; ++j) { const f32x4 x = {pg8::bf_lo(v[q][j].x), pg8::bf_hi(v[q][j].x), pg8::bf_lo(v[q][j].y), pg8::bf_hi(v[q][j].y)}; xr[64 * j] = (x * rA[q] + rB[q]) * wv[j] + bv[j]; } } }
    }
}
typedef short bf16x8 __attribute__((ext_vector_type(8)));
constexpr int H_QT = 0, H_KT = 17408, H_KTT = 34816, H_VTT = 53248, H_P = 71680, H_ST = 80896, H_TOT = 115712, H_VEC = 117760;
constexpr int LDQ = 272, LD64 = 144;
constexpr size_t TMP_SF = 0, TMP_DS = 16 * MiB;
__device__ __forceinline__ f32x4 mfma16(bf16x8 a, bf16x8 b, f32x4 c) { return __builtin_amdgcn_mfma_f32_16x16x32_bf16(a, b, c, 0, 0, 0); }
__device__ __forceinline__ void hgrn_pass1(const Frame& F, unsigned char* ws) {
    bf16* PB = (bf16*)(ws + WS_PH);
    LAS unsigned char* L = F.lds + RING_OFF;
    const int k = F.tid & 127, qd = F.tid >> 7, w = F.wave, li = F.lane & 15, lq = F.lane >> 4;
    LAS float* TOT = (LAS float*)(L + H_TOT); LAS float* VEC = (LAS float*)(L + H_VEC);
    for (int unit = F.vcu; unit < 256; unit += F.G) {
        const int b = unit >> 5, h = (unit >> 3) & 3, seg = unit & 7, row_base = b * SEQ + seg * 256;
        f32x4 S[8];
#pragma unroll
        for (int vt = 0; vt < 8; ++vt) S[vt] = (f32x4){0.f, 0.f, 0.f, 0.f};
        float Bprev = 0.f;
        unsigned short rq[16], rl[16], rv[16];
        { const bf16* p0 = PB + (size_t)(row_base + qd * 16) * 2560 + h * 128 + k;
#pragma unroll
          for (int i = 0; i < 16; ++i) { const bf16* p = p0 + (size_t)i * 2560; rq[i] = p[0]; rl[i] = p[512]; rv[i] = p[1024]; } }
        for (int c = 0; c < 4; ++c) {
            bf16* prow = PB + (size_t)(row_base + c * 64 + qd * 16) * 2560 + h * 128 + k;
            float lf[16], qh[16]; unsigned vr[16];
#pragma unroll
            for (int i = 0; i < 16; ++i) { qh[i] = b2f(rq[i]); lf[i] = b2f(rl[i]); vr[i] = rv[i]; }
            if (c < 3) { const bf16* p0 = prow + (size_t)64 * 2560;
#pragma unroll
                for (int i = 0; i < 16; ++i) { const bf16* p = p0 + (size_t)i * 2560; rq[i] = p[0]; rl[i] = p[512]; rv[i] = p[1024]; } }
            float cs[16]; cs[0] = lf[0];
#pragma unroll
            for (int i = 1; i < 16; ++i) cs[i] = cs[i - 1] + lf[i];
            TOT[qd * 128 + k] = cs[15];
            __syncthreads();
            const float t0 = TOT[k], t1 = TOT[128 + k], t2 = TOT[256 + k], t3 = TOT[384 + k];
            const float off = (qd > 0 ? t0 : 0.f) + (qd > 1 ? t1 : 0.f) + (qd > 2 ? t2 : 0.f), bref = t0 + t1, btot = bref + t2 + t3;
            const float eqb = __expf(bref + Bprev);
            unsigned ktp[8], vtp[8];
#pragma unroll
            for (int i = 0; i < 16; ++i) {
                const float d = fminf(fmaxf(cs[i] + off - bref, -80.f), 80.f);
                const float E1 = __expf(d), E2 = __expf(-d), f = __expf(lf[i]);
                const float qt = qh[i] * E1, kt = (1.f - f) * E2;
                const int t = qd * 16 + i; const unsigned kb = f2bf(kt);
                *(LAS bf16*)(L + H_QT + t * LDQ + k * 2) = (bf16)f2bf(qt);
                *(LAS bf16*)(L + H_KT + t * LDQ + k * 2) = (bf16)kb;
                if (i & 1) { ktp[i >> 1] |= kb << 16; vtp[i >> 1] |= vr[i] << 16; } else { ktp[i >> 1] = kb; vtp[i >> 1] = vr[i]; }
                prow[(size_t)i * 2560] = (bf16)f2bf(qt * eqb);
            }
            *(LAS v4u*)(L + H_KTT + k * LD64 + qd * 32) = (v4u){ktp[0], ktp[1], ktp[2], ktp[3]}; *(LAS v4u*)(L + H_KTT + k * LD64 + qd * 32 + 16) = (v4u){ktp[4], ktp[5], ktp[6], ktp[7]};
            *(LAS v4u*)(L + H_VTT + k * LD64 + qd * 32) = (v4u){vtp[0], vtp[1], vtp[2], vtp[3]}; *(LAS v4u*)(L + H_VTT + k * LD64 + qd * 32 + 16) = (v4u){vtp[4], vtp[5], vtp[6], vtp[7]};
            if (qd == 0) { VEC[k] = __expf(bref); VEC[128 + k] = __expf(btot - bref); }
            Bprev += btot;
            __syncthreads();
            { const f32x4 eb = *(const LAS f32x4*)(VEC + 16 * w + 4 * lq);
#pragma unroll
              for (int vt = 0; vt < 8; ++vt) { S[vt] = S[vt] * eb;
                  *(LAS v2u*)(L + H_ST + (16 * vt + li) * LDQ + (16 * w + 4 * lq) * 2) = (v2u){pk2(S[vt][0], S[vt][1]), pk2(S[vt][2], S[vt][3])}; } }
            { const int ti = w >> 1;
#pragma unroll
              for (int q2 = 0; q2 < 2; ++q2) { const int si = 2 * (w & 1) + q2; f32x4 acc = {0.f, 0.f, 0.f, 0.f};
                  if (si <= ti) {
#pragma unroll
                      for (int ks = 0; ks < 4; ++ks) acc = mfma16(*(const LAS bf16x8*)(L + H_KT + (16 * si + li) * LDQ + (32 * ks + 8 * lq) * 2), *(const LAS bf16x8*)(L + H_QT + (16 * ti + li) * LDQ + (32 * ks + 8 * lq) * 2), acc);
                      if (si == ti) {
#pragma unroll
                          for (int r = 0; r < 4; ++r) if (4 * lq + r > li) acc[r] = 0.f; } }
                  *(LAS v2u*)(L + H_P + (16 * ti + li) * LD64 + (16 * si + 4 * lq) * 2) = (v2u){pk2(acc[0], acc[1]), pk2(acc[2], acc[3])}; } }
            __syncthreads();
            { const int ti = w & 3, vt0 = 4 * (w >> 2), nps = (ti >> 1) + 1;
              bf16x8 qf[4], pf[2];
#pragma unroll
              for (int ks = 0; ks < 4; ++ks) qf[ks] = *(const LAS bf16x8*)(L + H_QT + (16 * ti + li) * LDQ + (32 * ks + 8 * lq) * 2);
#pragma unroll
              for (int ks = 0; ks < 2; ++ks) pf[ks] = *(const LAS bf16x8*)(L + H_P + (16 * ti + li) * LD64 + (32 * ks + 8 * lq) * 2);
              bf16* orow = PB + (size_t)(row_base + c * 64 + 16 * ti + li) * 2560 + 1024 + h * 128 + 4 * lq;
#pragma unroll
              for (int j = 0; j < 4; ++j) { const int vrow = 16 * (vt0 + j) + li; f32x4 acc = {0.f, 0.f, 0.f, 0.f};
#pragma unroll
                  for (int ks = 0; ks < 4; ++ks) acc = mfma16(*(const LAS bf16x8*)(L + H_ST + vrow * LDQ + (32 * ks + 8 * lq) * 2), qf[ks], acc);
                  acc = mfma16(*(const LAS bf16x8*)(L + H_VTT + vrow * LD64 + (8 * lq) * 2), pf[0], acc);
                  if (nps > 1) acc = mfma16(*(const LAS bf16x8*)(L + H_VTT + vrow * LD64 + (32 + 8 * lq) * 2), pf[1], acc);
                  *(v2u*)(orow + 16 * (vt0 + j)) = (v2u){pk2(acc[0], acc[1]), pk2(acc[2], acc[3])}; } }
            { bf16x8 kf[2];
#pragma unroll
              for (int ks = 0; ks < 2; ++ks) kf[ks] = *(const LAS bf16x8*)(L + H_KTT + (16 * w + li) * LD64 + (32 * ks + 8 * lq) * 2);
              const f32x4 cf = *(const LAS f32x4*)(VEC + 128 + 16 * w + 4 * lq);
#pragma unroll
              for (int vt = 0; vt < 8; ++vt) {
#pragma unroll
                  for (int ks = 0; ks < 2; ++ks) S[vt] = mfma16(kf[ks], *(const LAS bf16x8*)(L + H_VTT + (16 * vt + li) * LD64 + (32 * ks + 8 * lq) * 2), S[vt]);
                  S[vt] = S[vt] * cf; } }
        }
        float* SF = (float*)(ws + WS_TMP + TMP_SF) + (size_t)unit * 16384;
#pragma unroll
        for (int vt = 0; vt < 8; ++vt)
#pragma unroll
            for (int r = 0; r < 4; ++r) SF[(16 * w + 4 * lq + r) * 128 + 16 * vt + li] = S[vt][r];
        if (qd == 0) ((float*)(ws + WS_TMP + TMP_DS))[unit * 128 + k] = __expf(Bprev);
        __syncthreads();
    }
}
__device__ __forceinline__ void hgrn_pass2(const Frame& F, unsigned char* ws, const float* gw, float* o_state  ) {
    bf16* PB = (bf16*)(ws + WS_PH); bf16* A2 = (bf16*)(ws + WS_A2);
    LAS unsigned char* L = F.lds + RING_OFF;
    const int w = F.wave, li = F.lane & 15, lq = F.lane >> 4, v4 = (F.tid & 31) * 4, kg = F.tid >> 5;
    const float* SFall = (const float*)(ws + WS_TMP + TMP_SF); const float* DSall = (const float*)(ws + WS_TMP + TMP_DS);
    for (int unit = F.vcu; unit < 256; unit += F.G) {
        const int b = unit >> 5, h = (unit >> 3) & 3, seg = unit & 7, row_base = b * SEQ + seg * 256;
        f32x4 Sin[8];
#pragma unroll
        for (int i = 0; i < 8; ++i) Sin[i] = (f32x4){0.f, 0.f, 0.f, 0.f};
        for (int j0 = 0; j0 < seg; j0 += 2) {
            f32x4 sf[2][8]; float dj[2][8];
#pragma unroll
            for (int jj = 0; jj < 2; ++jj) if (j0 + jj < seg) { const float* SFj = SFall + (size_t)(unit - seg + j0 + jj) * 16384; const float* Dj = DSall + (size_t)(unit - seg + j0 + jj) * 128;
#pragma unroll
                for (int i = 0; i < 8; ++i) { const int kk = kg * 8 + i; sf[jj][i] = *(const f32x4*)(SFj + kk * 128 + v4); dj[jj][i] = Dj[kk]; } }
#pragma unroll
            for (int jj = 0; jj < 2; ++jj) if (j0 + jj < seg) {
#pragma unroll
                for (int i = 0; i < 8; ++i) Sin[i] = Sin[i] * dj[jj][i] + sf[jj][i]; }
        }
        if (seg == 7) { const float* SF7 = SFall + (size_t)unit * 16384; const float* D7 = DSall + (size_t)unit * 128; float* dst = o_state + (size_t)(b * NH + h) * 16384;
#pragma unroll
            for (int i = 0; i < 8; ++i) { const int kk = kg * 8 + i; *(f32x4*)(dst + kk * 128 + v4) = Sin[i] * D7[kk] + *(const f32x4*)(SF7 + kk * 128 + v4); } }
        if (seg > 0) {
#pragma unroll
            for (int c4 = 0; c4 < 4; ++c4) *(LAS v4u*)(L + (v4 + c4) * LDQ + (kg * 8) * 2) = (v4u){pk2(Sin[0][c4], Sin[1][c4]), pk2(Sin[2][c4], Sin[3][c4]), pk2(Sin[4][c4], Sin[5][c4]), pk2(Sin[6][c4], Sin[7][c4])}; }
        __syncthreads();
#pragma unroll 1
        for (int u2 = 0; u2 < 2; ++u2) { const int idx = 2 * w + u2, row = row_base + (idx >> 2) * 64 + 16 * (idx & 3) + li;
            const bf16* prow = PB + (size_t)row * 2560 + h * 128;
            f32x4 o[8]; v2u gpre[8];
#pragma unroll
            for (int vt = 0; vt < 8; ++vt) gpre[vt] = *(const v2u*)(prow + 1536 + 16 * vt + 4 * lq);
#pragma unroll
            for (int vt = 0; vt < 8; ++vt) { const v2u raw = *(const v2u*)(prow + 1024 + 16 * vt + 4 * lq); o[vt] = (f32x4){pg8::bf_lo(raw.x), pg8::bf_hi(raw.x), pg8::bf_lo(raw.y), pg8::bf_hi(raw.y)}; }
            if (seg > 0) { bf16x8 qf[4];
#pragma unroll
                for (int ks = 0; ks < 4; ++ks) qf[ks] = *(const bf16x8*)(prow + 32 * ks + 8 * lq);
#pragma unroll
                for (int vt = 0; vt < 8; ++vt)
#pragma unroll
                    for (int ks = 0; ks < 4; ++ks) o[vt] = mfma16(*(const LAS bf16x8*)(L + (16 * vt + li) * LDQ + (32 * ks + 8 * lq) * 2), qf[ks], o[vt]); }
            float ss = 0.f;
#pragma unroll
            for (int vt = 0; vt < 8; ++vt) ss += (o[vt][0] * o[vt][0] + o[vt][1] * o[vt][1]) + (o[vt][2] * o[vt][2] + o[vt][3] * o[vt][3]);
            ss += __shfl_xor(ss, 16); ss += __shfl_xor(ss, 32);
            const float sc = rsqrtf(ss * (1.f / DV) + RMS_EPS);
#pragma unroll
            for (int vt = 0; vt < 8; ++vt) { const int v = 16 * vt + 4 * lq; const f32x4 gn = *(const f32x4*)(gw + v); const v2u graw = gpre[vt];
                const f32x4 g = {pg8::bf_lo(graw.x), pg8::bf_hi(graw.x), pg8::bf_lo(graw.y), pg8::bf_hi(graw.y)}; const f32x4 r = o[vt] * sc * gn * g;
                *(v2u*)(A2 + (size_t)row * D + h * 128 + v) = (v2u){pk2(r[0], r[1]), pk2(r[2], r[3])}; } }
        __syncthreads();
    }
}
__device__ __forceinline__ float wave_dpp_add(float v, int ctrl_sel) {
    const int x = __float_as_int(v);
    int y;
    if (ctrl_sel == 0) y = __builtin_amdgcn_update_dpp(0, x, 0xB1, 0xF, 0xF, true);
    else if (ctrl_sel == 1) y = __builtin_amdgcn_update_dpp(0, x, 0x4E, 0xF, 0xF, true);
    else if (ctrl_sel == 2) y = __builtin_amdgcn_update_dpp(0, x, 0x141, 0xF, 0xF, true);
    else y = __builtin_amdgcn_update_dpp(0, x, 0x140, 0xF, 0xF, true);
    return v + __int_as_float(y);
}
__device__ __forceinline__ float wave_sum64(float v) {
    v = wave_dpp_add(v, 0); v = wave_dpp_add(v, 1); v = wave_dpp_add(v, 2); v = wave_dpp_add(v, 3);
    const int x = __float_as_int(v);
    return (__int_as_float(__builtin_amdgcn_readlane(x, 0)) + __int_as_float(__builtin_amdgcn_readlane(x, 16))) + (__int_as_float(__builtin_amdgcn_readlane(x, 32)) + __int_as_float(__builtin_amdgcn_readlane(x, 48)));
}
__device__ __forceinline__ void conf_phase(const Frame& F, const Args& a, int e, int zo) {
    const bf16* PB = (const bf16*)(a.ws + WS_PH); bf16* A2 = (bf16*)(a.ws + WS_A2);
    const float* dww = a.in[zo + 9] + (size_t)e * CK * CW; const float* dwb = a.in[zo + 10] + e * CW; const float* lnw = a.in[zo + 11] + e * CW; const float* lnb = a.in[zo + 12] + e * CW;
    LAS float* WL = (LAS float*)(F.lds + RING_OFF);
    { f32x4 wv[8];
#pragma unroll
      for (int q = 0; q < 8; ++q) { const int i = F.tid + q * NWAVES * 64; wv[q] = (i < CK * CW / 4) ? ((const f32x4*)dww)[i] : (f32x4){0.f, 0.f, 0.f, 0.f}; }
#pragma unroll
      for (int q = 0; q < 8; ++q) { const int i = F.tid + q * NWAVES * 64; ((LAS f32x4*)WL)[i] = wv[q]; } }
    __syncthreads();
    const int gw = F.vcu * NWAVES + F.wave, NGW = F.G * NWAVES, ch = 8 * F.lane;
    LAS unsigned char* US = F.lds + RING_OFF + (CK + 1) * CW * 4;
    for (int blk = F.vcu; blk < MP / 64; blk += F.G) {
        const int wrow0 = blk * 64, wt0 = wrow0 & (SEQ - 1), row0 = wrow0 + 8 * F.wave;
        f32x4 res[2][8];
#pragma unroll
        for (int ps = 0; ps < 2; ++ps) {
            const int c4 = 256 * ps + 4 * F.lane;
            __syncthreads();
            { v4u xx[6];
#pragma unroll
              for (int q = 0; q < 6; ++q) { const int idx = F.tid + q * NWAVES * 64, r = idx >> 5, c16 = idx & 31; int rr = wrow0 - 30 + r; rr = rr < wrow0 - wt0 ? wrow0 - wt0 : (rr > wrow0 + 63 ? wrow0 + 63 : rr);
                  xx[q] = *(const v4u*)(PB + (size_t)rr * 2560 + 2048 + 256 * ps + 8 * c16); }
#pragma unroll
              for (int q = 0; q < 6; ++q) { const int idx = F.tid + q * NWAVES * 64, r = idx >> 5, c16 = idx & 31; const bool ok = (r < 94) && (wt0 - 30 + r >= 0);
                  *(LAS v4u*)(US + r * 512 + 16 * c16) = ok ? xx[q] : (v4u){0u, 0u, 0u, 0u}; } }
            __syncthreads();
            f32x4 acc[8], sl[8];
#pragma unroll
            for (int i = 0; i < 8; ++i) { acc[i] = (f32x4){0.f, 0.f, 0.f, 0.f}; sl[i] = (f32x4){0.f, 0.f, 0.f, 0.f}; }
            const LAS unsigned char* up = US + (8 * F.wave) * 512 + 8 * F.lane; const LAS float* wp = WL + c4;
            v2u rwn0 = *(const LAS v2u*)up, rwn1 = *(const LAS v2u*)(up + 512);
            f32x4 wn0 = *(const LAS f32x4*)wp, wn1 = *(const LAS f32x4*)(wp + CW);
#pragma unroll 1
            for (int q = 0; q < 5; ++q) {
#pragma unroll
                for (int p = 0; p < 8; ++p) { const int r = 8 * q + p;
                    const v2u rw = rwn0; sl[p] = wn0; rwn0 = rwn1; wn0 = wn1;
                    { const int r2 = r + 2, ru = r2 < 39 ? r2 : 39, rwt = r2 < CK ? r2 : CK; rwn1 = *(const LAS v2u*)(up + ru * 512); wn1 = *(const LAS f32x4*)(wp + rwt * CW); }
                    const f32x4 uu = {pg8::bf_lo(rw.x), pg8::bf_hi(rw.x), pg8::bf_lo(rw.y), pg8::bf_hi(rw.y)};
#pragma unroll
                    for (int i = 0; i < 8; ++i) acc[i] += sl[(p - i) & 7] * uu; } }
            const f32x4 bb = *(const f32x4*)(dwb + c4);
#pragma unroll
            for (int i = 0; i < 8; ++i) res[ps][i] = acc[i] + bb;
        }
        const f32x4 w0 = *(const f32x4*)(lnw + 4 * F.lane), w1 = *(const f32x4*)(lnw + 256 + 4 * F.lane), c0 = *(const f32x4*)(lnb + 4 * F.lane), c1 = *(const f32x4*)(lnb + 256 + 4 * F.lane);
#pragma unroll
        for (int i = 0; i < 8; ++i) {
            const f32x4 x0 = res[0][i], x1 = res[1][i];
            const float mean = wave_sum64((x0[0] + x0[1]) + (x0[2] + x0[3]) + (x1[0] + x1[1]) + (x1[2] + x1[3])) * (1.f / CW);
            const f32x4 d0 = x0 - mean, d1 = x1 - mean;
            const float var = wave_sum64((d0[0] * d0[0] + d0[1] * d0[1]) + (d0[2] * d0[2] + d0[3] * d0[3]) + (d1[0] * d1[0] + d1[1] * d1[1]) + (d1[2] * d1[2] + d1[3] * d1[3])) * (1.f / CW);
            const float rs = rsqrtf(var + LN_EPS);
            f32x4 y0 = d0 * rs * w0 + c0, y1 = d1 * rs * w1 + c1;
#pragma unroll
            for (int j = 0; j < 4; ++j) { y0[j] = pg8::fsilu(y0[j]); y1[j] = pg8::fsilu(y1[j]); }
            bf16* op = A2 + (size_t)(row0 + i) * D + HW + 4 * F.lane;
            *(v2u*)op = (v2u){pk2(y0[0], y0[1]), pk2(y0[2], y0[3])}; *(v2u*)(op + 256) = (v2u){pk2(y1[0], y1[1]), pk2(y1[2], y1[3])}; }
    }
    __syncthreads();
}
__device__ __forceinline__ void conf_sample_token(const Frame& F, const Args& a, int e, int zo, int bs) {
    const bf16* PB = (const bf16*)(a.ws + WS_PH); bf16* A2 = (bf16*)(a.ws + WS_A2);
    const float* dww = a.in[zo + 9] + (size_t)e * CK * CW; const float* dwb = a.in[zo + 10] + e * CW; const float* lnw = a.in[zo + 11] + e * CW; const float* lnb = a.in[zo + 12] + e * CW;
    const float* cbuf = a.in[zo + 3] + ((size_t)e * DEC + bs) * 30 * CW;
    LAS float* PS = (LAS float*)(F.lds + RING_OFF);
    const int ch = 8 * F.lane;
    f32x4 h0[4], h1[4], w0[4], w1[4];
#pragma unroll
    for (int q = 0; q < 4; ++q) { const int j = F.wave + 8 * q;
        if (j < CK - 1) { h0[q] = *(const f32x4*)(cbuf + (size_t)j * CW + ch); h1[q] = *(const f32x4*)(cbuf + (size_t)j * CW + ch + 4); }
        else if (j == CK - 1) { const v4u raw = *(const v4u*)(PB + (size_t)(MP + bs) * 2560 + 2048 + ch);
            h0[q] = (f32x4){pg8::bf_lo(raw.x), pg8::bf_hi(raw.x), pg8::bf_lo(raw.y), pg8::bf_hi(raw.y)}; h1[q] = (f32x4){pg8::bf_lo(raw.z), pg8::bf_hi(raw.z), pg8::bf_lo(raw.w), pg8::bf_hi(raw.w)}; }
        else { h0[q] = (f32x4){0.f, 0.f, 0.f, 0.f}; h1[q] = h0[q]; }
        const int jw = j < CK ? j : 0; w0[q] = *(const f32x4*)(dww + (size_t)jw * CW + ch); w1[q] = *(const f32x4*)(dww + (size_t)jw * CW + ch + 4); }
    f32x4 p0 = {0.f, 0.f, 0.f, 0.f}, p1 = p0;
#pragma unroll
    for (int q = 0; q < 4; ++q) { p0 += w0[q] * h0[q]; p1 += w1[q] * h1[q]; }
    *(LAS f32x4*)(PS + F.wave * CW + ch) = p0; *(LAS f32x4*)(PS + F.wave * CW + ch + 4) = p1;
    __syncthreads();
    if (F.wave == 0) {
        f32x4 x0 = *(const f32x4*)(dwb + ch), x1 = *(const f32x4*)(dwb + ch + 4);
#pragma unroll
        for (int q = 0; q < 8; ++q) { x0 += *(const LAS f32x4*)(PS + q * CW + ch); x1 += *(const LAS f32x4*)(PS + q * CW + ch + 4); }
        const f32x4 g0 = *(const f32x4*)(lnw + ch), g1 = *(const f32x4*)(lnw + ch + 4), c0 = *(const f32x4*)(lnb + ch), c1 = *(const f32x4*)(lnb + ch + 4);
        const float mean = wave_sum64((x0[0] + x0[1]) + (x0[2] + x0[3]) + (x1[0] + x1[1]) + (x1[2] + x1[3])) * (1.f / CW);
        const f32x4 d0 = x0 - mean, d1 = x1 - mean;
        const float var = wave_sum64((d0[0] * d0[0] + d0[1] * d0[1]) + (d0[2] * d0[2] + d0[3] * d0[3]) + (d1[0] * d1[0] + d1[1] * d1[1]) + (d1[2] * d1[2] + d1[3] * d1[3])) * (1.f / CW);
        const float rs = rsqrtf(var + LN_EPS);
        f32x4 y0 = d0 * rs * g0 + c0, y1 = d1 * rs * g1 + c1;
#pragma unroll
        for (int j = 0; j < 4; ++j) { y0[j] = pg8::fsilu(y0[j]); y1[j] = pg8::fsilu(y1[j]); }
        *(v4u*)(A2 + (size_t)(MP + bs) * D + HW + ch) = (v4u){pk2(y0[0], y0[1]), pk2(y0[2], y0[3]), pk2(y1[0], y1[1]), pk2(y1[2], y1[3])};
    }
    __syncthreads();
}
__device__ __forceinline__ void hgrn_sample_phase(const Frame& F, const Args& a, int e, int zo) {
    const bf16* PB = (const bf16*)(a.ws + WS_PH); bf16* A2 = (bf16*)(a.ws + WS_A2);
    const float* S0all = a.in[zo + 2] + (size_t)e * DEC * NH * DK * DV; const float* gw = a.in[zo + 8] + e * DV;
    float* o_hs = a.out + (size_t)MT * D + (size_t)2 * NB * NH * DK * DV + (size_t)2 * NB * 30 * CW + (size_t)2 * NB * 2 * D + (size_t)e * DEC * NH * DK * DV;
    LAS float* RED = (LAS float*)(F.lds + RING_OFF);
    const int v4 = (F.tid & 31) * 4, kg = F.tid >> 5;
    for (int unit0 = F.vcu; unit0 < DEC * NH; unit0 += 2 * F.G) {
        f32x4 s0v[2][8], vv[2]; float qq[2][8], lf[2][8];
#pragma unroll
        for (int uu = 0; uu < 2; ++uu) { const int unit = unit0 + uu * F.G; if (unit < DEC * NH) { const int bs = unit >> 2, h = unit & 3;
            const bf16* pr = PB + (size_t)(MP + bs) * 2560 + h * 128; const float* S0 = S0all + (size_t)unit * 16384;
            const v2u vraw = *(const v2u*)(pr + 1024 + v4); vv[uu] = (f32x4){pg8::bf_lo(vraw.x), pg8::bf_hi(vraw.x), pg8::bf_lo(vraw.y), pg8::bf_hi(vraw.y)};
            const v4u qraw = *(const v4u*)(pr + kg * 8), lraw = *(const v4u*)(pr + 512 + kg * 8);
            qq[uu][0] = pg8::bf_lo(qraw.x); qq[uu][1] = pg8::bf_hi(qraw.x); qq[uu][2] = pg8::bf_lo(qraw.y); qq[uu][3] = pg8::bf_hi(qraw.y); qq[uu][4] = pg8::bf_lo(qraw.z); qq[uu][5] = pg8::bf_hi(qraw.z); qq[uu][6] = pg8::bf_lo(qraw.w); qq[uu][7] = pg8::bf_hi(qraw.w);
            lf[uu][0] = pg8::bf_lo(lraw.x); lf[uu][1] = pg8::bf_hi(lraw.x); lf[uu][2] = pg8::bf_lo(lraw.y); lf[uu][3] = pg8::bf_hi(lraw.y); lf[uu][4] = pg8::bf_lo(lraw.z); lf[uu][5] = pg8::bf_hi(lraw.z); lf[uu][6] = pg8::bf_lo(lraw.w); lf[uu][7] = pg8::bf_hi(lraw.w);
#pragma unroll
            for (int j = 0; j < 8; ++j) s0v[uu][j] = *(const f32x4*)(S0 + (kg * 8 + j) * 128 + v4); } }
#pragma unroll
        for (int uu = 0; uu < 2; ++uu) { const int unit = unit0 + uu * F.G; if (unit < DEC * NH) { const int bs = unit >> 2, h = unit & 3;
            const bf16* pr = PB + (size_t)(MP + bs) * 2560 + h * 128; float* Sn = o_hs + (size_t)unit * 16384;
            f32x4 part = {0.f, 0.f, 0.f, 0.f};
#pragma unroll
            for (int j = 0; j < 8; ++j) { const float f = __expf(lf[uu][j]); const f32x4 sx = s0v[uu][j] * f + vv[uu] * (1.f - f); *(f32x4*)(Sn + (kg * 8 + j) * 128 + v4) = sx; part += sx * qq[uu][j]; }
            *(LAS f32x4*)(RED + kg * 128 + v4) = part;
            __syncthreads();
            float o = 0.f;
            if (F.tid < 128) {
#pragma unroll
                for (int g = 0; g < 16; ++g) o += RED[g * 128 + F.tid];
                const float ss = wave_sum64(o * o);
                if (F.lane == 0) RED[2048 + F.wave] = ss; }
            __syncthreads();
            if (F.tid < 128) { const float sc = rsqrtf((RED[2048] + RED[2049]) * (1.f / DV) + RMS_EPS);
                A2[(size_t)(MP + bs) * D + h * 128 + F.tid] = (bf16)f2bf(o * sc * gw[F.tid] * b2f(pr[1536 + F.tid])); }
            __syncthreads(); } }
    }
}
__device__ __forceinline__ void sconv_phase(const Frame& F, const Args& a, int e, int zo) {
    const bf16* BGZ = (const bf16*)(a.ws + WS_PH); bf16* A2 = (bf16*)(a.ws + WS_A2);
    const float* cw = a.in[zo + 14] + (size_t)e * 3 * D;
    const int gw = F.vcu * NWAVES + F.wave, NGW = F.G * NWAVES;
    for (int u = gw; u < (MP / 8) * 2; u += NGW) {
        const int half = u & 1, row0 = (u >> 1) * 8, t0 = row0 & (SEQ - 1), ch = half * 512 + 8 * F.lane;
        f32x4 wq[3][2];
#pragma unroll
        for (int j = 0; j < 3; ++j) { wq[j][0] = *(const f32x4*)(cw + j * D + ch); wq[j][1] = *(const f32x4*)(cw + j * D + ch + 4); }
        f32x4 z[10][2];
#pragma unroll
        for (int r = 0; r < 10; ++r) { z[r][0] = (f32x4){0.f, 0.f, 0.f, 0.f}; z[r][1] = z[r][0];
            if (t0 - 2 + r >= 0) { const v4u raw = *(const v4u*)(BGZ + (size_t)(row0 - 2 + r) * 2048 + 1024 + ch);
                z[r][0] = (f32x4){pg8::bf_lo(raw.x), pg8::bf_hi(raw.x), pg8::bf_lo(raw.y), pg8::bf_hi(raw.y)}; z[r][1] = (f32x4){pg8::bf_lo(raw.z), pg8::bf_hi(raw.z), pg8::bf_lo(raw.w), pg8::bf_hi(raw.w)}; } }
        v4u graw[8];
#pragma unroll
        for (int i = 0; i < 8; ++i) graw[i] = *(const v4u*)(BGZ + (size_t)(row0 + i) * 2048 + ch);
#pragma unroll
        for (int i = 0; i < 8; ++i) { const v4u raw = graw[i];
            const f32x4 g0 = {pg8::bf_lo(raw.x), pg8::bf_hi(raw.x), pg8::bf_lo(raw.y), pg8::bf_hi(raw.y)}, g1 = {pg8::bf_lo(raw.z), pg8::bf_hi(raw.z), pg8::bf_lo(raw.w), pg8::bf_hi(raw.w)};
            const f32x4 y0 = g0 * (wq[0][0] * z[i][0] + wq[1][0] * z[i + 1][0] + wq[2][0] * z[i + 2][0]), y1 = g1 * (wq[0][1] * z[i][1] + wq[1][1] * z[i + 1][1] + wq[2][1] * z[i + 2][1]);
            *(v4u*)(A2 + (size_t)(row0 + i) * D + ch) = (v4u){pk2(y0[0], y0[1]), pk2(y0[2], y0[3]), pk2(y1[0], y1[1]), pk2(y1[2], y1[3])}; }
    }
    const float* sbuf = a.in[zo + 4] + (size_t)e * DEC * 2 * D;
    for (int u = gw; u < DEC * 2; u += NGW) { const int half = u & 1, bs = u >> 1, ch = half * 512 + 8 * F.lane, row = MP + bs;
        const v4u zr = *(const v4u*)(BGZ + (size_t)row * 2048 + 1024 + ch), gr = *(const v4u*)(BGZ + (size_t)row * 2048 + ch);
        const f32x4 z0 = {pg8::bf_lo(zr.x), pg8::bf_hi(zr.x), pg8::bf_lo(zr.y), pg8::bf_hi(zr.y)}, z1 = {pg8::bf_lo(zr.z), pg8::bf_hi(zr.z), pg8::bf_lo(zr.w), pg8::bf_hi(zr.w)};
        const f32x4 g0 = {pg8::bf_lo(gr.x), pg8::bf_hi(gr.x), pg8::bf_lo(gr.y), pg8::bf_hi(gr.y)}, g1 = {pg8::bf_lo(gr.z), pg8::bf_hi(gr.z), pg8::bf_lo(gr.w), pg8::bf_hi(gr.w)};
        const float* h0 = sbuf + ((size_t)bs * 2 + 0) * D + ch; const float* h1 = sbuf + ((size_t)bs * 2 + 1) * D + ch;
        const f32x4 y0 = g0 * (*(const f32x4*)(cw + ch) * *(const f32x4*)h0 + *(const f32x4*)(cw + D + ch) * *(const f32x4*)h1 + *(const f32x4*)(cw + 2 * D + ch) * z0);
        const f32x4 y1 = g1 * (*(const f32x4*)(cw + ch + 4) * *(const f32x4*)(h0 + 4) + *(const f32x4*)(cw + D + ch + 4) * *(const f32x4*)(h1 + 4) + *(const f32x4*)(cw + 2 * D + ch + 4) * z1);
        *(v4u*)(A2 + (size_t)row * D + ch) = (v4u){pk2(y0[0], y0[1]), pk2(y0[2], y0[3]), pk2(y1[0], y1[1]), pk2(y1[2], y1[3])}; }
}
__device__ __forceinline__ void p_even_mixer1(const Frame& F0, const Args& a, int e, int zo) {
    const Frame F = phase_frame(F0);
    hgrn_pass1(F, a.ws);
    conf_phase(F, a, e, zo);
}
__device__ __forceinline__ void p_even_mixer2(const Frame& F0, const Args& a, int e, int zo) {
    const Frame F = phase_frame(F0);
    hgrn_pass2(F, a.ws, a.in[zo + 8] + e * DV, a.out + (size_t)MT * D + (size_t)e * NB * NH * DK * DV);
    for (int u = F.vcu; u < 256; u += F.G) if ((u & 7) < 4) conf_sample_token(F, a, e, zo, (u >> 3) * 4 + (u & 7));
    hgrn_sample_phase(F, a, e, zo);
}
__device__ __forceinline__ void p_odd_mixer(const Frame& F0, const Args& a, int e, int zo) {
    const Frame F = phase_frame(F0);
    sconv_phase(F, a, e, zo);
}
__device__ __forceinline__ int bx_now() { int b = (int)blockIdx.x; asm volatile("" : "+s"(b)); return b; }
__device__ __forceinline__ const float* stats_ptr(const unsigned char* ws, int i) { return (const float*)(ws + (i == 0 ? WS_STATS0 : WS_STATS + (size_t)(i - 1) * STATS_BYTES)); }
__global__ void __launch_bounds__(NWAVES * 64, 2) mk_fwd(Args args) {
    extern __shared__ __attribute__((aligned(16))) unsigned char lds[];
    Frame F;
    F.lds = (LAS unsigned char*)lds;
    F.tid = threadIdx.x; F.lane = F.tid & 63; F.wave = __builtin_amdgcn_readfirstlane(F.tid >> 6);
    F.G = gridDim.x; { const int bx = blockIdx.x; F.vcu = (F.G % 8 == 0) ? (bx % 8) * (F.G / 8) + bx / 8 : bx; }
    unsigned char* ws = args.ws;
    gu32* ctl = (gu32*)(ws + WS_CTL);
    for (int u = F.tid; u < (LDS_BYTES - LDSCTL_OFF) / 4; u += NWAVES * 64) ((LAS unsigned*)(F.lds + LDSCTL_OFF))[u] = 0u;
    __syncthreads();
    XcdBarrier bar; bar.bar = (unsigned*)(ctl + CW_BAR) + args.li * XCD_BAR_WORDS; bar.x = 0; bar.st = nullptr;
    bar = xcd_barrier_post((unsigned*)(ctl + CW_BAR) + args.li * XCD_BAR_WORDS, (volatile LAS unsigned*)(F.lds + MISC_OFF) + 8);
#define IN(k) true
#define SEAM(k) do { XcdBarrier _b; _b.bar = (unsigned*)(args.ws + WS_CTL) + CW_BAR; _b.x = xb_xcc_id(); _b.st = (volatile LAS unsigned*)(F.lds + MISC_OFF) + 8; xcd_barrier(_b); } while (0)
    bf16* Za = (bf16*)(ws + WS_ZA); bf16* Zb = (bf16*)(ws + WS_ZB); bf16* A2 = (bf16*)(ws + WS_A2); bf16* PH = (bf16*)(ws + WS_PH);
    float* out = args.out;
    float* o_hp = out + (size_t)MT * D; float* o_cp = o_hp + (size_t)2 * NB * NH * DK * DV; float* o_sp = o_cp + (size_t)2 * NB * 30 * CW;
    float* o_hs = o_sp + (size_t)2 * NB * 2 * D; float* o_cs = o_hs + (size_t)2 * DEC * NH * DK * DV; float* o_ss = o_cs + (size_t)2 * DEC * 30 * CW;

    if (IN(0)) { p0_prologue(F, args); SEAM(0); }
    for (int l = 0; l < 4; ++l) {
        int zo; asm volatile("s_mov_b32 %0, 0" : "=s"(zo));
        const int pb = 1 + 6 * l, e = l >> 1;
        const unsigned char* wl = ws + WS_W + (size_t)l * W_LAYER;
        const float* cv = (const float*)(ws + WS_CVEC) + (size_t)l * CVEC_LAYER;
        if (IN(pb)) {
            pg8::Gemm g{Za, (const bf16*)(wl + W_IN), MP, EIN, D}; pg8::StaticOrder S; S.init(MP, EIN, F.G, bx_now());

            int l_a = l; asm volatile("" : "+s"(l_a));
            pg8::LnIn ln{stats_ptr(ws, 2 * l_a), cv, cv + EIN};
            if ((l & 1) == 0) { pg8::EpiEvenIn E{ln, PH, (const float*)(ws + WS_LBS) + e * HW, o_cp + (size_t)e * NB * 30 * CW, o_cs + (size_t)e * DEC * 30 * CW};
                pg8::gemm_phase<pg8::EpiEvenIn, pg8::StaticOrder, true, true>(F.lds + RING_OFF, g, S, E, F.wave);
                { int Gq = F.G; asm volatile("" : "+s"(Gq)); const int nmu = g.N >> 5, mfirst = (nmu <= Gq / 2 || Gq < 256) ? (Gq - nmu > 0 ? Gq - nmu : 0) : Gq / 2; for (int mu = (int)blockIdx.x - mfirst; mu >= 0 && mu < nmu; mu += Gq - mfirst) pg8::mini_ring(F.lds + RING_OFF, g.A, g.Bt, g.K, E, mu, F.wave);
                  if (l == 0) { const int w2s = (F.G == 256) ? P_IW2 : 0; if (mfirst > 0) { if ((int)blockIdx.x < mfirst) p_convert_tail(F, args, P_IIN, P_ILAYER - w2s, (int)blockIdx.x, mfirst); } else p_convert_tail(F, args, P_IIN, P_ILAYER - w2s, (int)blockIdx.x, F.G); } } }
            else { pg8::EpiOddIn E{ln, PH, o_sp + (size_t)e * NB * 2 * D, o_ss + (size_t)e * DEC * 2 * D};
                pg8::gemm_phase<pg8::EpiOddIn, pg8::StaticOrder, true, true>(F.lds + RING_OFF, g, S, E, F.wave);
                { int Gq = F.G; asm volatile("" : "+s"(Gq)); const int nmu = g.N >> 5, mfirst = (nmu <= Gq / 2 || Gq < 256) ? (Gq - nmu > 0 ? Gq - nmu : 0) : Gq / 2; for (int mu = (int)blockIdx.x - mfirst; mu >= 0 && mu < nmu; mu += Gq - mfirst) pg8::mini_ring(F.lds + RING_OFF, g.A, g.Bt, g.K, E, mu, F.wave); } }
            SEAM(pb);
        }
        if (IN(pb + 1)) { if ((l & 1) == 0) p_even_mixer1(F, args, e, zo); else p_odd_mixer(F, args, e, zo); SEAM(pb + 1); }
        if (IN(pb + 2) && (l & 1) == 0) { p_even_mixer2(F, args, e, zo); SEAM(pb + 2); }
        if (IN(pb + 3)) {
            pg8::Gemm g{A2, (const bf16*)(wl + W_OUT), MP, D, D}; pg8::StaticOrder S; S.init(MP, D, F.G, bx_now());
            int l_b = l; asm volatile("" : "+s"(l_b));
            pg8::EpiRes<false> E{Za, stats_ptr(ws, 2 * l_b), l_b > 0 ? args.in[zo + 21] + (size_t)(l_b - 1) * D : (const float*)(ws + WS_ONES), l_b > 0 ? args.in[zo + 22] + (size_t)(l_b - 1) * D : (const float*)(ws + WS_ZEROS),
                                 Zb, nullptr, (float*)stats_ptr(ws, 2 * l + 1)};
            pg8::gemm_phase<pg8::EpiRes<false>, pg8::StaticOrder, true, true>(F.lds + RING_OFF, g, S, E, F.wave);
            SEAM(pb + 3);
        }
        if (IN(pb + 4)) {
            unsigned* sctr = (unsigned*)(ctl + CW_SCTR) + 64 * l;
            {
                int l_c = l; asm volatile("" : "+s"(l_c));
                pg8::EpiRes<false> Eo{Za, stats_ptr(ws, 2 * l_c), l_c > 0 ? args.in[zo + 21] + (size_t)(l_c - 1) * D : (const float*)(ws + WS_ONES), l_c > 0 ? args.in[zo + 22] + (size_t)(l_c - 1) * D : (const float*)(ws + WS_ZEROS),
                                      Zb, nullptr, (float*)stats_ptr(ws, 2 * l + 1)};
                const int nmo = D >> 5, mfo = F.G > nmo ? F.G - nmo : 0; unsigned ndone = 0u;
                for (int mu = (int)blockIdx.x - mfo; mu >= 0 && mu < nmo; mu += F.G - mfo) { pg8::mini_ring(F.lds + RING_OFF, A2, (const bf16*)(wl + W_OUT), D, Eo, mu, F.wave); ++ndone; }
                if (ndone) sample_publish(F, sctr, ndone);
            }
            pg8::Gemm g{Zb, (const bf16*)(wl + W_13), MP, NUP, D}; pg8::StaticOrder S; S.init(MP, NUP, F.G, bx_now());
            pg8::EpiUp E{pg8::LnIn{stats_ptr(ws, 2 * l + 1), cv + 2 * EIN, cv + 2 * EIN + NUP}, PH};
            pg8::gemm_phase<pg8::EpiUp, pg8::StaticOrder, true, true>(F.lds + RING_OFF, g, S, E, F.wave);
            { int Gq = F.G; asm volatile("" : "+s"(Gq)); const int nmu = g.N >> 5, mfirst = (nmu <= Gq / 2 || Gq < 256) ? (Gq - nmu > 0 ? Gq - nmu : 0) : Gq / 2;
              const int mfo2 = F.G > (D >> 5) ? F.G - (D >> 5) : 0, uhi = (mfo2 > mfirst && 2 * (mfo2 - mfirst) >= nmu) ? mfo2 : F.G;
              if ((int)blockIdx.x >= mfirst && (int)blockIdx.x < uhi) { sample_wait(F, sctr, (unsigned)(D >> 5));
                  for (int mu = (int)blockIdx.x - mfirst; mu >= 0 && mu < nmu; mu += uhi - mfirst) pg8::mini_ring(F.lds + RING_OFF, g.A, g.Bt, g.K, E, mu, F.wave); } }
            if (F.G == 256 && (int)blockIdx.x >= 128) { const int wi = (int)blockIdx.x - 128;
                if (l == 0) p_convert_tail(F, args, P_ILAYER - P_IW2, P_ILAYER, wi, 128);
                if (l < 3) { const int xs = (l == 0) ? 768 : 1792; p_convert_tail(F, args, (l + 2) * P_ILAYER - xs, (l + 2) * P_ILAYER, wi, 128); } }
            SEAM(pb + 4);
        }
        if (IN(pb + 5)) {
            pg8::Gemm g{PH, (const bf16*)(wl + W_2), MP, D, DFF}; pg8::StaticOrder S; S.init(MP, D, F.G, bx_now());

            { pg8::EpiRes<false> E{Zb, stats_ptr(ws, 2 * l + 1), args.in[zo + 19] + (size_t)l * D, args.in[zo + 20] + (size_t)l * D, Za, nullptr, (float*)stats_ptr(ws, 2 * l + 2)};
                pg8::gemm_phase<pg8::EpiRes<false>, pg8::StaticOrder, true, true>(F.lds + RING_OFF, g, S, E, F.wave);
                { int Gq = F.G; asm volatile("" : "+s"(Gq)); const int nmu = g.N >> 5, mfirst = (nmu <= Gq / 2 || Gq < 256) ? (Gq - nmu > 0 ? Gq - nmu : 0) : Gq / 2; for (int mu = (int)blockIdx.x - mfirst; mu >= 0 && mu < nmu; mu += Gq - mfirst) pg8::mini_ring(F.lds + RING_OFF, g.A, g.Bt, g.K, E, mu, F.wave);
                  if (l < 3) { if (mfirst > 0) { if ((int)blockIdx.x < mfirst) { p_convert_tail(F, args, (l + 1) * P_ILAYER, (l + 2) * P_ILAYER - ((F.G == 256) ? (l == 0 ? 768 : 1792) : 0), (int)blockIdx.x, mfirst); if (l == 0) p_state_copies_tail(F, args, (int)blockIdx.x, mfirst); } }
                  else { p_convert_tail(F, args, (l + 1) * P_ILAYER, (l + 2) * P_ILAYER - ((F.G == 256) ? (l == 0 ? 768 : 1792) : 0), (int)blockIdx.x, F.G); if (l == 0) p_state_copies_tail(F, args, (int)blockIdx.x, F.G); } } } }
            SEAM(pb + 5);
        }
    }
    if (IN(25)) p_final_ln(F, args);
#undef IN
#undef SEAM
}
extern "C" void kernel_launch(void* const* d_in, const int* in_sizes, int n_in, void* d_out, int out_size, void* d_ws, size_t ws_size, hipStream_t stream) {
    static int grid = 0;
    if (grid == 0) {
        if (n_in != 23 || ws_size < WS_END) { fprintf(stderr, "kernel_launch: built for 23 inputs and >= %zu bytes of workspace; got n_in %d, ws %zu; nothing launched\n", (size_t)WS_END, n_in, ws_size); grid = -1; return; }
        int dev = 0, cus = 0;
        if (hipGetDevice(&dev) != hipSuccess || hipDeviceGetAttribute(&cus, hipDeviceAttributeMultiprocessorCount, dev) != hipSuccess) { grid = -1; return; }
        if (hipFuncSetAttribute((const void*)mk_fwd, hipFuncAttributeMaxDynamicSharedMemorySize, LDS_BYTES) != hipSuccess) { fprintf(stderr, "kernel_launch: hipFuncSetAttribute failed\n"); grid = -1; return; }
        grid = cus;
    }
    if (grid < 0) return;
    hipMemsetAsync((char*)d_ws + WS_CTL, 0, CTL_ZERO_BYTES, stream);
    Args a{};
    for (int i = 0; i < 23; ++i) a.in[i] = (const float*)d_in[i];
    a.out = (float*)d_out; a.ws = (unsigned char*)d_ws;
    int li = 0;
    auto run = [&](int lo, int hi) { a.ph_lo = lo; a.ph_hi = hi; a.li = li++; hipLaunchKernelGGL(mk_fwd, dim3(grid), dim3(NWAVES * 64), LDS_BYTES, stream, a); };
    run(0, 26);
}
```

Before: 1.890 ms.

## Use XCD-local seams and write-through stores to cheapen grid barriers

Each block records its XCD id, and a flag marks whether any block's mixer-phase data crosses XCDs. When the data stays within one XCD, mixer seams use an XCD-local counter barrier instead of the global one. Other seams skip the agent release fence, relying instead on write-through (sc1) stores added to epilogues and conversion paths and on nontemporal loads. The two-level barrier now signals completion through a single top generation word, and the sample-publish release fence is removed. This aims to cut the cost of L2 writeback and cross-XCD synchronisation at the roughly 25 seams per step, but it risks memory-ordering bugs if any store that a later phase consumes is not written through.

```diff
diff --git a/kernel.hip b/kernel.hip
--- a/kernel.hip
+++ b/kernel.hip
@@ -85,6 +85,8 @@
 #pragma unroll
     for (int q = 0; q < 4; ++q) { const float mu = sv[q].x * (1.f / 1024.f), var = fmaxf(sv[q].y * (1.f / 1024.f) - mu * mu, 0.f); rA[q] = __builtin_amdgcn_rsqf(var + LN_EPS_); rB[q] = -rA[q] * mu; }
 }
+__device__ __forceinline__ void st16_wt_e(void* p, u32x4 v) { asm volatile("global_store_dwordx4 %0, %1, off sc1\n\ts_nop 1" :: "v"(p), "v"(v) : "memory"); }
+__device__ __forceinline__ void st16_sel(void* p, u32x4 v, bool wt) { if (wt) st16_wt_e(p, v); else *(u32x4*)p = v; }
 __device__ __forceinline__ u32x4 pack8(const f32x4& v0, const f32x4& v1) { u32x4 w; w.x = cvt_pk_bf16(v0[0], v0[1]); w.y = cvt_pk_bf16(v0[2], v0[3]); w.z = cvt_pk_bf16(v1[0], v1[1]); w.w = cvt_pk_bf16(v1[2], v1[3]); return w; }
 
 struct EpiEvenIn {
@@ -102,7 +104,7 @@
                     bf16_t* rowp = PB + (size_t)row * 2560 + gcol0; \
                     _Pragma("unroll") for (int bj = 0; bj < 2; ++bj) { f32x4 v[2]; \
                         _Pragma("unroll") for (int n = 0; n < 2; ++n) { const f32x4 xv = acc[ai][bj][m][n] * rA + (k1[bj][n] * rB + k2[bj][n]); v[n] = FN; } \
-                        *(u32x4*)(rowp + bj * HALF) = pack8(v[0], v[1]); } } } } while (0)
+                        st16_sel(rowp + bj * HALF, pack8(v[0], v[1]), (rowmask & 0x200) != 0); } } } } while (0)
             if (type == 0) EVEN_ROWS(vsilu(xv) * 0.08838834764831845f);
             else if (type == 1) { f32x4 lbv[2][2];
 #pragma unroll
@@ -123,7 +125,7 @@
 #pragma unroll
                     for (int n = 0; n < 2; ++n) { const f32x4 a = acc[ai][0][m][n] * rA + (k1[0][n] * rB + k2[0][n]), g = acc[ai][1][m][n] * rA + (k1[1][n] * rB + k2[1][n]);
                         v[n] = a * vsig(g); }
-                    *(u32x4*)(PB + (size_t)row * 2560 + 2048 + oc) = pack8(v[0], v[1]);
+                    st16_sel(PB + (size_t)row * 2560 + 2048 + oc, pack8(v[0], v[1]), (rowmask & 0x200) != 0);
                     if (row < MP_) { const int t = row & 2047; if (t >= 2018) { float* p = newc_p + ((size_t)(row >> 11) * 30 + (t - 2018)) * 512 + oc; *(f32x4*)p = v[0]; *(f32x4*)(p + 4) = v[1]; } }
                     else if (row < MP_ + NSMP_) { float* p = newc_s + ((size_t)(row - MP_) * 30 + 29) * 512 + oc; *(f32x4*)p = v[0]; *(f32x4*)(p + 4) = v[1]; } } }
         }
@@ -145,7 +147,7 @@
                     bf16_t* rowp = BGZ + (size_t)row * 2048 + gcol0;
 #pragma unroll
                     for (int bj = 0; bj < 2; ++bj) { const f32x4 v0 = acc[ai][bj][m][0] * rA + (k1[bj][0] * rB + k2[bj][0]), v1 = acc[ai][bj][m][1] * rA + (k1[bj][1] * rB + k2[bj][1]);
-                        *(u32x4*)(rowp + bj * HALF) = pack8(v0, v1); } } }
+                        st16_sel(rowp + bj * HALF, pack8(v0, v1), (rowmask & 0x200) != 0); } } }
         } else {
             const int oc = (pn - 4) * 128 + wc * 32 + 8 * fq;
 #pragma unroll
@@ -155,7 +157,7 @@
                     f32x4 v[2];
 #pragma unroll
                     for (int n = 0; n < 2; ++n) { const f32x4 a = acc[ai][0][m][n] * rA + (k1[0][n] * rB + k2[0][n]), g = acc[ai][1][m][n] * rA + (k1[1][n] * rB + k2[1][n]); v[n] = a * g; }
-                    *(u32x4*)(BGZ + (size_t)row * 2048 + 1024 + oc) = pack8(v[0], v[1]);
+                    st16_sel(BGZ + (size_t)row * 2048 + 1024 + oc, pack8(v[0], v[1]), (rowmask & 0x200) != 0);
                     if (row < MP_) { const int t = row & 2047; if (t >= 2046) { float* p = news_p + ((size_t)(row >> 11) * 2 + (t - 2046)) * 1024 + oc; *(f32x4*)p = v[0]; *(f32x4*)(p + 4) = v[1]; } }
                     else if (row < MP_ + NSMP_) { float* p = news_s + ((size_t)(row - MP_) * 2 + 1) * 1024 + oc; *(f32x4*)p = v[0]; *(f32x4*)(p + 4) = v[1]; } } }
         }
@@ -177,7 +179,7 @@
 #pragma unroll
                 for (int n = 0; n < 2; ++n) { const f32x4 a = acc[ai][0][m][n] * rA + (k1[0][n] * rB + k2[0][n]), g = acc[ai][1][m][n] * rA + (k1[1][n] * rB + k2[1][n]);
                     v[n] = vsilu(a) * g; }
-                *(u32x4*)(H + (size_t)row * 2816 + oc) = pack8(v[0], v[1]); }
+                st16_sel(H + (size_t)row * 2816 + oc, pack8(v[0], v[1]), (rowmask & 0x200) != 0); }
     }
 };
 template <bool F32OUT> struct EpiRes {
@@ -205,7 +207,7 @@
                     const PG8_LAS f32x4* kp = (const PG8_LAS f32x4*)(ev + 2048 + (wc * 32 + 8 * fq + bj * HALF) * 4);
                     f32x4 z0 = ((x0 * rA + rB) * kp[0] + kp[64]) * ALPHA_ + acc[ai][bj][m][0], z1 = ((x1 * rA + rB) * kp[1] + kp[65]) * ALPHA_ + acc[ai][bj][m][1];
                     if (F32OUT) { if (row < MP_ + NSMP_) { float* p = Fout + (size_t)row * 1024 + gcol0 + bj * HALF; *(f32x4*)p = z0; *(f32x4*)(p + 4) = z1; } }
-                    else { const u32x4 w = pack8(z0, z1); *(u32x4*)(Zout + (size_t)row * 1024 + gcol0 + bj * HALF) = w;
+                    else { const u32x4 w = pack8(z0, z1); st16_sel(Zout + (size_t)row * 1024 + gcol0 + bj * HALF, w, (rowmask & 0x200) != 0);
                         z0 = (f32x4){bf_lo(w.x), bf_hi(w.x), bf_lo(w.y), bf_hi(w.y)}; z1 = (f32x4){bf_lo(w.z), bf_hi(w.z), bf_lo(w.w), bf_hi(w.w)}; }
                     s += (z0[0] + z0[1]) + (z0[2] + z0[3]) + (z1[0] + z1[1]) + (z1[2] + z1[3]);
                     q += (z0[0] * z0[0] + z0[1] * z0[1]) + (z0[2] * z0[2] + z0[3] * z0[3]) + (z1[0] * z1[0] + z1[1] * z1[1]) + (z1[2] * z1[2] + z1[3] * z1[3]); }
@@ -328,7 +330,7 @@
 #pragma unroll
                 for (int n = 0; n < 2; ++n) { big[0][bj][m][n] = acc[bj][n]; big[1][bj][m][n] = (f32x4){0.f, 0.f, 0.f, 0.f}; }
         Unit u; u.pm = MP_ / BM; u.pn = j;
-        E(big, u, rsel, wc, fr, fq, 1 << w, lds + EPV_OFF);
+        E(big, u, rsel, wc, fr, fq, (1 << w) | 0x200, lds + EPV_OFF);
     }
     asm volatile("s_waitcnt lgkmcnt(0)" ::: "memory"); __builtin_amdgcn_s_barrier(); asm volatile("" ::: "memory");
 }
@@ -476,6 +478,7 @@
 constexpr size_t WS_ZA = 102 * MiB, WS_ZB = 135 * MiB, WS_A2 = 168 * MiB, WS_PH = 201 * MiB, WS_TMP = 291 * MiB, WS_END = 324 * MiB;
 static_assert(WS_STATS + 8 * STATS_BYTES <= WS_SMALL && WS_CVEC + 4 * CVEC_LAYER * 4 <= WS_W && WS_W + 4 * W_LAYER <= WS_ZA && WS_ZA + (size_t)MTP * D * 2 <= WS_ZB && WS_ZB + (size_t)MTP * D * 2 <= WS_A2 &&
               WS_A2 + (size_t)MTP * D * 2 <= WS_PH && WS_PH + (size_t)MTP * DFF * 2 <= WS_TMP && WS_TMP + (size_t)MTP * HW * 4 <= WS_END, "d_ws map");
+constexpr int CW_XID = 176 * 1024, CW_NONLOC = CW_XID + 512, CW_XLOC = CW_XID + 1024;
 constexpr int CW_TMO = 0, CW_CODE = 1, CW_BAR = 4096, CW_SCTR = 160 * 1024;
 constexpr int RING_OFF = 0, RING_BYTES = 131072, LDSCTL_OFF = RING_BYTES, MISC_OFF = LDSCTL_OFF + 320, LDS_BYTES = 147456;
 static_assert(pg8::EPV_OFF >= MISC_OFF + 256 && pg8::EPV_OFF + 2 * pg8::EPV_BYTES <= LDS_BYTES, "epilogue-vector buffers live above the ring and the barrier words");
@@ -492,6 +495,8 @@
 typedef float f32x2_cv __attribute__((ext_vector_type(2)));
 typedef __bf16 bf16x2_cv __attribute__((ext_vector_type(2)));
 __device__ __forceinline__ unsigned pk2(float lo, float hi) { const f32x2_cv v = {lo, hi}; const bf16x2_cv b = __builtin_convertvector(v, bf16x2_cv); return __builtin_bit_cast(unsigned, b); }
+__device__ __forceinline__ void st16_wt(void* p, f32x4 v) { asm volatile("global_store_dwordx4 %0, %1, off sc1\n\ts_nop 1" :: "v"(p), "v"(v) : "memory"); }
+__device__ __forceinline__ void st2_wt(void* p, unsigned v) { asm volatile("global_store_short %0, %1, off sc1" :: "v"(p), "v"(v) : "memory"); }
 __device__ __forceinline__ unsigned f2bf(float f) { return pk2(f, 0.f) & 0xffffu; }
 __device__ __forceinline__ float bfr(float f) { return __uint_as_float(f2bf(f) << 16); }
 __device__ __forceinline__ float b2f(bf16 b) { return __uint_as_float((unsigned)b << 16); }
@@ -534,10 +539,8 @@
     nloc = mine > 0u ? mine : 1u; nx = cnt > 0u ? cnt : 1u;
 }
 
-__device__ __forceinline__ void xcd_barrier(const XcdBarrier& b) {
-    asm volatile("s_waitcnt vmcnt(0)" ::: "memory");
-    __syncthreads();
-    if (threadIdx.x == 0) {
+__device__ __forceinline__ void xcd_barrier_t0(const XcdBarrier& b, const bool wb = true) {
+    {
         unsigned* bar = b.bar;
         __builtin_amdgcn_s_waitcnt(0);
         unsigned nloc = b.st[0], nx = b.st[1];
@@ -545,16 +548,15 @@
         const unsigned old = xb_add(&bar[XB_XSUB(b.x)], 1u);
         const unsigned gen = old / nloc;
         if (old + 1u == (gen + 1u) * nloc) {
-            __builtin_amdgcn_fence(__ATOMIC_RELEASE, "agent");
+            if (wb) __builtin_amdgcn_fence(__ATOMIC_RELEASE, "agent");
             asm volatile("buffer_inv sc1" ::: "memory");
             asm volatile("s_waitcnt vmcnt(0)" ::: "memory");
             const unsigned og = xb_add(&bar[XB_TOP], 1u);
             const unsigned tg = og / nx;
-            if (og + 1u == (tg + 1u) * nx) {
-#pragma unroll
-                for (unsigned j = 0; j < 16; ++j) (void)xb_add(&bar[XB_XGEN(j)], 1u);
-            } else XB_SPIN(xb_ld(&bar[XB_XGEN(b.x)]) == gen, bar);
+            if (og + 1u == (tg + 1u) * nx) xb_add(&bar[XB_TOPGEN], 1u);
+            else XB_SPIN(xb_ld(&bar[XB_TOPGEN]) == tg, bar);
             __builtin_amdgcn_fence(__ATOMIC_ACQUIRE, "workgroup");
+            xb_add(&bar[XB_XGEN(b.x)], 1u);
             asm volatile("s_waitcnt vmcnt(0)" ::: "memory");
         } else {
             asm volatile("buffer_inv sc1" ::: "memory");
@@ -563,6 +565,45 @@
             asm volatile("s_waitcnt vmcnt(0)" ::: "memory");
         }
     }
+}
+__device__ __forceinline__ void xcd_barrier(const XcdBarrier& b) {
+    asm volatile("s_waitcnt vmcnt(0)" ::: "memory");
+    __syncthreads();
+    if (threadIdx.x == 0) {
+        xcd_barrier_t0(b);
+    }
+    __syncthreads();
+}
+
+__device__ __forceinline__ void xcd_local_t0(const XcdBarrier& b, unsigned* ctr) {
+    __builtin_amdgcn_s_waitcnt(0);
+    unsigned nloc = b.st[0]; nloc = nloc ? nloc : 1u;
+    asm volatile("buffer_inv sc1" ::: "memory");
+    const unsigned old = xb_add(ctr, 1u);
+    const unsigned target = (old / nloc + 1u) * nloc;
+    XB_SPIN(xb_ld(ctr) < target, b.bar);
+    __builtin_amdgcn_fence(__ATOMIC_ACQUIRE, "workgroup");
+    asm volatile("s_waitcnt vmcnt(0)" ::: "memory");
+}
+__device__ __forceinline__ void xcd_seam_local(const XcdBarrier& b, unsigned* ctr, const unsigned* nonlocal_flag) {
+    asm volatile("s_waitcnt vmcnt(0)" ::: "memory");
+    __syncthreads();
+    if (threadIdx.x == 0) {
+        unsigned f = b.st[2];
+        if (f == 0u) { f = xb_ld(const_cast<unsigned*>(nonlocal_flag)) + 1u; b.st[2] = f; }
+        if (f == 1u) xcd_local_t0(b, ctr); else xcd_barrier_t0(b);
+    }
+    __syncthreads();
+}
+
+__device__ __forceinline__ void xcd_barrier_light(const XcdBarrier& b, const unsigned* nonlocal_flag) {
+    asm volatile("s_waitcnt vmcnt(0)" ::: "memory");
+    __syncthreads();
+    if (threadIdx.x == 0) {
+        unsigned f = b.st[2];
+        if (f == 0u) { f = xb_ld(const_cast<unsigned*>(nonlocal_flag)) + 1u; b.st[2] = f; }
+        xcd_barrier_t0(b, f != 1u);
+    }
     __syncthreads();
 }
 struct Args { const float* in[23]; float* out; unsigned char* ws; int ph_lo, ph_hi, li, pad; };
@@ -572,7 +613,7 @@
 struct PItem { const float* W; int N, K; const float* g; const float* be; bf16* WT; int drow0, k0, n0; float* c1; float* c2; };
 __device__ __forceinline__ void p0_item_load(const PItem& it, int lane, f32x4 (&v)[8]) {
 #pragma unroll
-    for (int i = 0; i < 8; ++i) v[i] = *(const GAS f32x4*)(it.W + (size_t)(it.k0 + 8 * i + (lane >> 3)) * it.N + it.n0 + 4 * (lane & 7));
+    for (int i = 0; i < 8; ++i) v[i] = __builtin_nontemporal_load((const GAS f32x4*)(it.W + (size_t)(it.k0 + 8 * i + (lane >> 3)) * it.N + it.n0 + 4 * (lane & 7)));
 }
 __device__ __forceinline__ void p0_item_process(const PItem& it, int lane, const f32x4 (&v)[8], LAS float* scr) {
     LAS float* gl = scr + 64 * 36 + 32; LAS float* bl = gl + 64;
@@ -591,7 +632,7 @@
 #pragma unroll
     for (int j = 0; j < 4; ++j) { const int n = (lane >> 3) + 8 * j; const LAS float* sp = scr + SCR_ROW(8 * c) + n;
         v4u o; o.x = pk2(sp[0 * 36] * g0[0], sp[1 * 36] * g0[1]); o.y = pk2(sp[2 * 36] * g0[2], sp[3 * 36] * g0[3]); o.z = pk2(sp[4 * 36] * g1[0], sp[5 * 36] * g1[1]); o.w = pk2(sp[6 * 36] * g1[2], sp[7 * 36] * g1[3]);
-        *(GAS v4u*)(it.WT + (size_t)(it.drow0 + n) * it.K + it.k0 + 8 * c) = o; }
+        st16_wt((void*)(it.WT + (size_t)(it.drow0 + n) * it.K + it.k0 + 8 * c), __builtin_bit_cast(f32x4, o)); }
     LDS_WAIT(); asm volatile("" ::: "memory");
 }
 __device__ __forceinline__ int in_src_col(int j, int odd) {
@@ -647,9 +688,9 @@
     constexpr size_t NC = (size_t)2 * DEC * 29 * (CW / 4);
     for (size_t i0 = gt; i0 < NC; i0 += 4 * NGT) { f32x4 t[4];
 #pragma unroll
-        for (int q = 0; q < 4; ++q) { const size_t i = i0 + q * NGT; if (i < NC) { const size_t c4 = i % (CW / 4), r = i / (CW / 4), ii = r % 29, eb = r / 29; t[q] = *(const f32x4*)(a.in[3] + (eb * 30 + ii + 1) * CW + c4 * 4); } }
-#pragma unroll
-        for (int q = 0; q < 4; ++q) { const size_t i = i0 + q * NGT; if (i < NC) { const size_t c4 = i % (CW / 4), r = i / (CW / 4), ii = r % 29, eb = r / 29; *(f32x4*)(o_cs + (eb * 30 + ii) * CW + c4 * 4) = t[q]; } } }
+        for (int q = 0; q < 4; ++q) { const size_t i = i0 + q * NGT; if (i < NC) { const size_t c4 = i % (CW / 4), r = i / (CW / 4), ii = r % 29, eb = r / 29; t[q] = __builtin_nontemporal_load((const f32x4*)(a.in[3] + (eb * 30 + ii + 1) * CW + c4 * 4)); } }
+#pragma unroll
+        for (int q = 0; q < 4; ++q) { const size_t i = i0 + q * NGT; if (i < NC) { const size_t c4 = i % (CW / 4), r = i / (CW / 4), ii = r % 29, eb = r / 29; st16_wt(o_cs + (eb * 30 + ii) * CW + c4 * 4, t[q]); } } }
     for (size_t i = gt; i < (size_t)2 * DEC * (D / 4); i += NGT) { const size_t c4 = i % (D / 4), eb = i / (D / 4);
         *(f32x4*)(o_ss + (eb * 2 + 0) * D + c4 * 4) = *(const f32x4*)(a.in[4] + (eb * 2 + 1) * D + c4 * 4); }
 }
@@ -665,7 +706,7 @@
         for (int q = 0; q < 4; ++q) { const int m = m0 + q * NGW;
             if (m < MT) { const GAS f32x4* xr = (const GAS f32x4*)(m < MP ? a.in[0] + (size_t)m * D : a.in[1] + (size_t)(m - MP) * D) + F.lane;
 #pragma unroll
-                for (int j = 0; j < 4; ++j) v[q][j] = xr[64 * j]; }
+                for (int j = 0; j < 4; ++j) v[q][j] = __builtin_nontemporal_load(xr + 64 * j); }
             else {
 #pragma unroll
                 for (int j = 0; j < 4; ++j) v[q][j] = (f32x4){0.f, 0.f, 0.f, 0.f}; } }
@@ -683,7 +724,6 @@
 }
 __device__ __forceinline__ void sample_publish(const Frame& F0, unsigned* ctr, unsigned n) {
     if (F0.wave == 0 && lane_id_now() == 0) {
-        __builtin_amdgcn_fence(__ATOMIC_RELEASE, "agent");
         asm volatile("s_waitcnt vmcnt(0)" ::: "memory");
         (void)__hip_atomic_fetch_add(ctr, n, __ATOMIC_RELAXED, __HIP_MEMORY_SCOPE_AGENT);
     }
@@ -711,11 +751,11 @@
         for (int q = 0; q < 8; ++q) { const int m = m0 + q * NGW < MT ? m0 + q * NGW : MT - 1; pg8::ln_row(st, m, rA[q], rB[q]);
             const GAS v2u* xr = (const GAS v2u*)(Z + (size_t)m * D) + F.lane;
 #pragma unroll
-            for (int j = 0; j < 4; ++j) v[q][j] = xr[64 * j]; }
+            for (int j = 0; j < 4; ++j) v[q][j] = __builtin_nontemporal_load(xr + 64 * j); }
 #pragma unroll
         for (int q = 0; q < 8; ++q) { const int m = m0 + q * NGW; if (m < MT) { GAS f32x4* xr = (GAS f32x4*)(a.out + (size_t)m * D) + F.lane;
 #pragma unroll
-            for (int j = 0; j < 4; ++j) { const f32x4 x = {pg8::bf_lo(v[q][j].x), pg8::bf_hi(v[q][j].x), pg8::bf_lo(v[q][j].y), pg8::bf_hi(v[q][j].y)}; xr[64 * j] = (x * rA[q] + rB[q]) * wv[j] + bv[j]; } } }
+            for (int j = 0; j < 4; ++j) { const f32x4 x = {pg8::bf_lo(v[q][j].x), pg8::bf_hi(v[q][j].x), pg8::bf_lo(v[q][j].y), pg8::bf_hi(v[q][j].y)}; st16_wt((void*)(xr + 64 * j), (x * rA[q] + rB[q]) * wv[j] + bv[j]); } } }
     }
 }
 typedef short bf16x8 __attribute__((ext_vector_type(8)));
@@ -959,7 +999,7 @@
     f32x4 h0[4], h1[4], w0[4], w1[4];
 #pragma unroll
     for (int q = 0; q < 4; ++q) { const int j = F.wave + 8 * q;
-        if (j < CK - 1) { h0[q] = *(const f32x4*)(cbuf + (size_t)j * CW + ch); h1[q] = *(const f32x4*)(cbuf + (size_t)j * CW + ch + 4); }
+        if (j < CK - 1) { h0[q] = __builtin_nontemporal_load((const f32x4*)(cbuf + (size_t)j * CW + ch)); h1[q] = __builtin_nontemporal_load((const f32x4*)(cbuf + (size_t)j * CW + ch + 4)); }
         else if (j == CK - 1) { const v4u raw = *(const v4u*)(PB + (size_t)(MP + bs) * 2560 + 2048 + ch);
             h0[q] = (f32x4){pg8::bf_lo(raw.x), pg8::bf_hi(raw.x), pg8::bf_lo(raw.y), pg8::bf_hi(raw.y)}; h1[q] = (f32x4){pg8::bf_lo(raw.z), pg8::bf_hi(raw.z), pg8::bf_lo(raw.w), pg8::bf_hi(raw.w)}; }
         else { h0[q] = (f32x4){0.f, 0.f, 0.f, 0.f}; h1[q] = h0[q]; }
@@ -981,7 +1021,7 @@
         f32x4 y0 = d0 * rs * g0 + c0, y1 = d1 * rs * g1 + c1;
 #pragma unroll
         for (int j = 0; j < 4; ++j) { y0[j] = pg8::fsilu(y0[j]); y1[j] = pg8::fsilu(y1[j]); }
-        *(v4u*)(A2 + (size_t)(MP + bs) * D + HW + ch) = (v4u){pk2(y0[0], y0[1]), pk2(y0[2], y0[3]), pk2(y1[0], y1[1]), pk2(y1[2], y1[3])};
+        { const v4u o_ = (v4u){pk2(y0[0], y0[1]), pk2(y0[2], y0[3]), pk2(y1[0], y1[1]), pk2(y1[2], y1[3])}; st16_wt(A2 + (size_t)(MP + bs) * D + HW + ch, __builtin_bit_cast(f32x4, o_)); }
     }
     __syncthreads();
 }
@@ -1001,13 +1041,13 @@
             qq[uu][0] = pg8::bf_lo(qraw.x); qq[uu][1] = pg8::bf_hi(qraw.x); qq[uu][2] = pg8::bf_lo(qraw.y); qq[uu][3] = pg8::bf_hi(qraw.y); qq[uu][4] = pg8::bf_lo(qraw.z); qq[uu][5] = pg8::bf_hi(qraw.z); qq[uu][6] = pg8::bf_lo(qraw.w); qq[uu][7] = pg8::bf_hi(qraw.w);
             lf[uu][0] = pg8::bf_lo(lraw.x); lf[uu][1] = pg8::bf_hi(lraw.x); lf[uu][2] = pg8::bf_lo(lraw.y); lf[uu][3] = pg8::bf_hi(lraw.y); lf[uu][4] = pg8::bf_lo(lraw.z); lf[uu][5] = pg8::bf_hi(lraw.z); lf[uu][6] = pg8::bf_lo(lraw.w); lf[uu][7] = pg8::bf_hi(lraw.w);
 #pragma unroll
-            for (int j = 0; j < 8; ++j) s0v[uu][j] = *(const f32x4*)(S0 + (kg * 8 + j) * 128 + v4); } }
+            for (int j = 0; j < 8; ++j) s0v[uu][j] = __builtin_nontemporal_load((const f32x4*)(S0 + (kg * 8 + j) * 128 + v4)); } }
 #pragma unroll
         for (int uu = 0; uu < 2; ++uu) { const int unit = unit0 + uu * F.G; if (unit < DEC * NH) { const int bs = unit >> 2, h = unit & 3;
             const bf16* pr = PB + (size_t)(MP + bs) * 2560 + h * 128; float* Sn = o_hs + (size_t)unit * 16384;
             f32x4 part = {0.f, 0.f, 0.f, 0.f};
 #pragma unroll
-            for (int j = 0; j < 8; ++j) { const float f = __expf(lf[uu][j]); const f32x4 sx = s0v[uu][j] * f + vv[uu] * (1.f - f); *(f32x4*)(Sn + (kg * 8 + j) * 128 + v4) = sx; part += sx * qq[uu][j]; }
+            for (int j = 0; j < 8; ++j) { const float f = __expf(lf[uu][j]); const f32x4 sx = s0v[uu][j] * f + vv[uu] * (1.f - f); st16_wt(Sn + (kg * 8 + j) * 128 + v4, sx); part += sx * qq[uu][j]; }
             *(LAS f32x4*)(RED + kg * 128 + v4) = part;
             __syncthreads();
             float o = 0.f;
@@ -1018,7 +1058,7 @@
                 if (F.lane == 0) RED[2048 + F.wave] = ss; }
             __syncthreads();
             if (F.tid < 128) { const float sc = rsqrtf((RED[2048] + RED[2049]) * (1.f / DV) + RMS_EPS);
-                A2[(size_t)(MP + bs) * D + h * 128 + F.tid] = (bf16)f2bf(o * sc * gw[F.tid] * b2f(pr[1536 + F.tid])); }
+                st2_wt(A2 + (size_t)(MP + bs) * D + h * 128 + F.tid, f2bf(o * sc * gw[F.tid] * b2f(pr[1536 + F.tid]))); }
             __syncthreads(); } }
     }
 }
@@ -1026,8 +1066,9 @@
     const bf16* BGZ = (const bf16*)(a.ws + WS_PH); bf16* A2 = (bf16*)(a.ws + WS_A2);
     const float* cw = a.in[zo + 14] + (size_t)e * 3 * D;
     const int gw = F.vcu * NWAVES + F.wave, NGW = F.G * NWAVES;
+    const bool xal = (NGW == MP / 8);
     for (int u = gw; u < (MP / 8) * 2; u += NGW) {
-        const int half = u & 1, row0 = (u >> 1) * 8, t0 = row0 & (SEQ - 1), ch = half * 512 + 8 * F.lane;
+        const int half = xal ? (u >= NGW ? 1 : 0) : (u & 1), row0 = (xal ? (u - half * NGW) : (u >> 1)) * 8, t0 = row0 & (SEQ - 1), ch = half * 512 + 8 * F.lane;
         f32x4 wq[3][2];
 #pragma unroll
         for (int j = 0; j < 3; ++j) { wq[j][0] = *(const f32x4*)(cw + j * D + ch); wq[j][1] = *(const f32x4*)(cw + j * D + ch + 4); }
@@ -1043,7 +1084,7 @@
         for (int i = 0; i < 8; ++i) { const v4u raw = graw[i];
             const f32x4 g0 = {pg8::bf_lo(raw.x), pg8::bf_hi(raw.x), pg8::bf_lo(raw.y), pg8::bf_hi(raw.y)}, g1 = {pg8::bf_lo(raw.z), pg8::bf_hi(raw.z), pg8::bf_lo(raw.w), pg8::bf_hi(raw.w)};
             const f32x4 y0 = g0 * (wq[0][0] * z[i][0] + wq[1][0] * z[i + 1][0] + wq[2][0] * z[i + 2][0]), y1 = g1 * (wq[0][1] * z[i][1] + wq[1][1] * z[i + 1][1] + wq[2][1] * z[i + 2][1]);
-            *(v4u*)(A2 + (size_t)(row0 + i) * D + ch) = (v4u){pk2(y0[0], y0[1]), pk2(y0[2], y0[3]), pk2(y1[0], y1[1]), pk2(y1[2], y1[3])}; }
+            { const v4u o_ = (v4u){pk2(y0[0], y0[1]), pk2(y0[2], y0[3]), pk2(y1[0], y1[1]), pk2(y1[2], y1[3])}; st16_wt(A2 + (size_t)(row0 + i) * D + ch, __builtin_bit_cast(f32x4, o_)); } }
     }
     const float* sbuf = a.in[zo + 4] + (size_t)e * DEC * 2 * D;
     for (int u = gw; u < DEC * 2; u += NGW) { const int half = u & 1, bs = u >> 1, ch = half * 512 + 8 * F.lane, row = MP + bs;
@@ -1053,7 +1094,7 @@
         const float* h0 = sbuf + ((size_t)bs * 2 + 0) * D + ch; const float* h1 = sbuf + ((size_t)bs * 2 + 1) * D + ch;
         const f32x4 y0 = g0 * (*(const f32x4*)(cw + ch) * *(const f32x4*)h0 + *(const f32x4*)(cw + D + ch) * *(const f32x4*)h1 + *(const f32x4*)(cw + 2 * D + ch) * z0);
         const f32x4 y1 = g1 * (*(const f32x4*)(cw + ch + 4) * *(const f32x4*)(h0 + 4) + *(const f32x4*)(cw + D + ch + 4) * *(const f32x4*)(h1 + 4) + *(const f32x4*)(cw + 2 * D + ch + 4) * z1);
-        *(v4u*)(A2 + (size_t)row * D + ch) = (v4u){pk2(y0[0], y0[1]), pk2(y0[2], y0[3]), pk2(y1[0], y1[1]), pk2(y1[2], y1[3])}; }
+        { const v4u o_ = (v4u){pk2(y0[0], y0[1]), pk2(y0[2], y0[3]), pk2(y1[0], y1[1]), pk2(y1[2], y1[3])}; st16_wt(A2 + (size_t)row * D + ch, __builtin_bit_cast(f32x4, o_)); } }
 }
 __device__ __forceinline__ void p_even_mixer1(const Frame& F0, const Args& a, int e, int zo) {
     const Frame F = phase_frame(F0);
@@ -1084,6 +1125,7 @@
     __syncthreads();
     XcdBarrier bar; bar.bar = (unsigned*)(ctl + CW_BAR) + args.li * XCD_BAR_WORDS; bar.x = 0; bar.st = nullptr;
     bar = xcd_barrier_post((unsigned*)(ctl + CW_BAR) + args.li * XCD_BAR_WORDS, (volatile LAS unsigned*)(F.lds + MISC_OFF) + 8);
+    if (threadIdx.x == 0) ctl[CW_XID + blockIdx.x] = xb_xcc_id() + 1u;
 #define IN(k) true
 #define SEAM(k) do { XcdBarrier _b; _b.bar = (unsigned*)(args.ws + WS_CTL) + CW_BAR; _b.x = xb_xcc_id(); _b.st = (volatile LAS unsigned*)(F.lds + MISC_OFF) + 8; xcd_barrier(_b); } while (0)
     bf16* Za = (bf16*)(ws + WS_ZA); bf16* Zb = (bf16*)(ws + WS_ZB); bf16* A2 = (bf16*)(ws + WS_A2); bf16* PH = (bf16*)(ws + WS_PH);
@@ -1092,6 +1134,12 @@
     float* o_hs = o_sp + (size_t)2 * NB * 2 * D; float* o_cs = o_hs + (size_t)2 * DEC * NH * DK * DV; float* o_ss = o_cs + (size_t)2 * DEC * 30 * CW;
 
     if (IN(0)) { p0_prologue(F, args); SEAM(0); }
+    if (F.wave == 0) { const int j_ = (int)(blockIdx.x & 7u) + 8 * (F.lane & 31);
+        const unsigned id_ = (F.G == 256) ? ctl[CW_XID + j_] : 0u;
+        if (__builtin_amdgcn_ballot_w64(id_ != xb_xcc_id() + 1u) != 0ull && F.lane == 0) (void)__hip_atomic_fetch_or((unsigned*)(args.ws + WS_CTL) + CW_NONLOC, 1u, __ATOMIC_RELAXED, __HIP_MEMORY_SCOPE_AGENT); }
+#define SEAM_LT(k) do { XcdBarrier _b; _b.bar = (unsigned*)(args.ws + WS_CTL) + CW_BAR; _b.x = xb_xcc_id(); _b.st = (volatile LAS unsigned*)(F.lds + MISC_OFF) + 8; xcd_barrier_light(_b, (const unsigned*)(args.ws + WS_CTL) + CW_NONLOC); } while (0)
+#define SEAM_L(k) do { XcdBarrier _b; _b.bar = (unsigned*)(args.ws + WS_CTL) + CW_BAR; _b.x = xb_xcc_id(); _b.st = (volatile LAS unsigned*)(F.lds + MISC_OFF) + 8; \
+        xcd_seam_local(_b, (unsigned*)(args.ws + WS_CTL) + CW_XLOC + 64 * _b.x, (const unsigned*)(args.ws + WS_CTL) + CW_NONLOC); } while (0)
     for (int l = 0; l < 4; ++l) {
         int zo; asm volatile("s_mov_b32 %0, 0" : "=s"(zo));
         const int pb = 1 + 6 * l, e = l >> 1;
@@ -1109,17 +1157,17 @@
             else { pg8::EpiOddIn E{ln, PH, o_sp + (size_t)e * NB * 2 * D, o_ss + (size_t)e * DEC * 2 * D};
                 pg8::gemm_phase<pg8::EpiOddIn, pg8::StaticOrder, true, true>(F.lds + RING_OFF, g, S, E, F.wave);
                 { int Gq = F.G; asm volatile("" : "+s"(Gq)); const int nmu = g.N >> 5, mfirst = (nmu <= Gq / 2 || Gq < 256) ? (Gq - nmu > 0 ? Gq - nmu : 0) : Gq / 2; for (int mu = (int)blockIdx.x - mfirst; mu >= 0 && mu < nmu; mu += Gq - mfirst) pg8::mini_ring(F.lds + RING_OFF, g.A, g.Bt, g.K, E, mu, F.wave); } }
-            SEAM(pb);
+            if (l == 0) SEAM(pb); else SEAM_LT(pb);
         }
-        if (IN(pb + 1)) { if ((l & 1) == 0) p_even_mixer1(F, args, e, zo); else p_odd_mixer(F, args, e, zo); SEAM(pb + 1); }
-        if (IN(pb + 2) && (l & 1) == 0) { p_even_mixer2(F, args, e, zo); SEAM(pb + 2); }
+        if (IN(pb + 1)) { if ((l & 1) == 0) p_even_mixer1(F, args, e, zo); else p_odd_mixer(F, args, e, zo); SEAM_L(pb + 1); }
+        if (IN(pb + 2) && (l & 1) == 0) { p_even_mixer2(F, args, e, zo); SEAM_L(pb + 2); }
         if (IN(pb + 3)) {
             pg8::Gemm g{A2, (const bf16*)(wl + W_OUT), MP, D, D}; pg8::StaticOrder S; S.init(MP, D, F.G, bx_now());
             int l_b = l; asm volatile("" : "+s"(l_b));
             pg8::EpiRes<false> E{Za, stats_ptr(ws, 2 * l_b), l_b > 0 ? args.in[zo + 21] + (size_t)(l_b - 1) * D : (const float*)(ws + WS_ONES), l_b > 0 ? args.in[zo + 22] + (size_t)(l_b - 1) * D : (const float*)(ws + WS_ZEROS),
                                  Zb, nullptr, (float*)stats_ptr(ws, 2 * l + 1)};
             pg8::gemm_phase<pg8::EpiRes<false>, pg8::StaticOrder, true, true>(F.lds + RING_OFF, g, S, E, F.wave);
-            SEAM(pb + 3);
+            SEAM_LT(pb + 3);
         }
         if (IN(pb + 4)) {
             unsigned* sctr = (unsigned*)(ctl + CW_SCTR) + 64 * l;
@@ -1141,7 +1189,7 @@
             if (F.G == 256 && (int)blockIdx.x >= 128) { const int wi = (int)blockIdx.x - 128;
                 if (l == 0) p_convert_tail(F, args, P_ILAYER - P_IW2, P_ILAYER, wi, 128);
                 if (l < 3) { const int xs = (l == 0) ? 768 : 1792; p_convert_tail(F, args, (l + 2) * P_ILAYER - xs, (l + 2) * P_ILAYER, wi, 128); } }
-            SEAM(pb + 4);
+            SEAM_LT(pb + 4);
         }
         if (IN(pb + 5)) {
             pg8::Gemm g{PH, (const bf16*)(wl + W_2), MP, D, DFF}; pg8::StaticOrder S; S.init(MP, D, F.G, bx_now());
@@ -1151,7 +1199,7 @@
                 { int Gq = F.G; asm volatile("" : "+s"(Gq)); const int nmu = g.N >> 5, mfirst = (nmu <= Gq / 2 || Gq < 256) ? (Gq - nmu > 0 ? Gq - nmu : 0) : Gq / 2; for (int mu = (int)blockIdx.x - mfirst; mu >= 0 && mu < nmu; mu += Gq - mfirst) pg8::mini_ring(F.lds + RING_OFF, g.A, g.Bt, g.K, E, mu, F.wave);
                   if (l < 3) { if (mfirst > 0) { if ((int)blockIdx.x < mfirst) { p_convert_tail(F, args, (l + 1) * P_ILAYER, (l + 2) * P_ILAYER - ((F.G == 256) ? (l == 0 ? 768 : 1792) : 0), (int)blockIdx.x, mfirst); if (l == 0) p_state_copies_tail(F, args, (int)blockIdx.x, mfirst); } }
                   else { p_convert_tail(F, args, (l + 1) * P_ILAYER, (l + 2) * P_ILAYER - ((F.G == 256) ? (l == 0 ? 768 : 1792) : 0), (int)blockIdx.x, F.G); if (l == 0) p_state_copies_tail(F, args, (int)blockIdx.x, F.G); } } } }
-            SEAM(pb + 5);
+            if (l < 3) SEAM_LT(pb + 5); else SEAM(pb + 5);
         }
     }
     if (IN(25)) p_final_ln(F, args);
```

Measured after the change: 1.849 ms, median of 2. 1.02x faster.
